# Performance work log

Measured on AMD Instinct MI355X. Metric: run time of the kernel, lower is better.

The kernel has to match this reference:

```python
"""Hybrid bidirectional encoder trunk: interleaved chunked gMLP spatial-gating layers and FNet-style grouped Fourier mixing layers, each followed by a dense SwiGLU FFN.

Inputs:  x_prompt (BATCH, SEQ, D_MODEL), x_sample (DEC_BATCH, DEC_SEQ, D_MODEL), plus the shared weights.
Outputs: (y_prompt (BATCH, SEQ, D_MODEL), y_sample (DEC_BATCH, DEC_SEQ, D_MODEL)).
Layer i uses token mixer (i mod 2): 0 -> chunked gMLP spatial gating, 1 -> grouped 2-D Fourier mixing.
"""
import jax, jax.numpy as jnp
from jax import lax

D_MODEL = 4096
BATCH = 8
SEQ = 2048
DEPTH = 2
DEC_BATCH = 2
DEC_SEQ = 4096

N_MIXERS = 2
N_A_LAYERS = (DEPTH + 1) // 2
N_B_LAYERS = DEPTH // 2
CHUNK = 128
D_U = D_MODEL
A_HEADS = 32
A_HEAD_DIM = D_U // A_HEADS
B_GROUPS = 8
B_GROUP_DIM = D_MODEL // B_GROUPS
D_FF = -(-8 * D_MODEL // (3 * 256)) * 256
EPS = 1e-6


def rmsnorm(x, g):
    xf = x.astype(jnp.float32)
    r = lax.rsqrt(jnp.mean(xf * xf, axis=-1, keepdims=True) + EPS)
    return (xf * r * g.astype(jnp.float32)).astype(x.dtype)


def layernorm(x, g, b):
    xf = x.astype(jnp.float32)
    mu = jnp.mean(xf, axis=-1, keepdims=True)
    xc = xf - mu
    r = lax.rsqrt(jnp.mean(xc * xc, axis=-1, keepdims=True) + EPS)
    return (xc * r * g.astype(jnp.float32) + b.astype(jnp.float32)).astype(x.dtype)


def gmlp_mixer(h, w_in, ln_g, ln_b, w_s, b_s, w_out):
    B, S, _ = h.shape
    z = jax.nn.gelu(h @ w_in)
    u, v = jnp.split(z, 2, axis=-1)
    v = layernorm(v, ln_g, ln_b)
    v = v.reshape(B, S // CHUNK, CHUNK, A_HEADS, A_HEAD_DIM)
    s = jnp.einsum('hpq,bcqhd->bcphd', w_s, v) + jnp.transpose(b_s)[None, None, :, :, None]
    s = s.reshape(B, S, D_U)
    return (u * s) @ w_out


def fourier_mixer(h, w_out):
    B, S, D = h.shape
    hf = h.astype(jnp.float32).reshape(B, S, B_GROUPS, B_GROUP_DIM)
    y = jnp.fft.fft2(hf, axes=(1, 3), norm='ortho').real
    y = y.astype(h.dtype).reshape(B, S, D)
    return y @ w_out


def swiglu(h, w_gate, w_up, w_down):
    return (jax.nn.silu(h @ w_gate) * (h @ w_up)) @ w_down


def trunk(x, a_norm_g, a_w_in, a_ln_g, a_ln_b, a_w_s, a_b_s, a_w_out,
          b_norm_g, b_w_out, ffn_norm_g, ffn_w_gate, ffn_w_up, ffn_w_down, final_norm_g):
    for i in range(DEPTH):
        j = i // N_MIXERS
        if i % N_MIXERS == 0:
            x = x + gmlp_mixer(rmsnorm(x, a_norm_g[j]), a_w_in[j], a_ln_g[j], a_ln_b[j],
                               a_w_s[j], a_b_s[j], a_w_out[j])
        else:
            x = x + fourier_mixer(rmsnorm(x, b_norm_g[j]), b_w_out[j])
        x = x + swiglu(rmsnorm(x, ffn_norm_g[i]), ffn_w_gate[i], ffn_w_up[i], ffn_w_down[i])
    return rmsnorm(x, final_norm_g)


def setup_inputs(seed: int = 0) -> dict:
    key = jax.random.key(seed)
    ks = jax.random.split(key, 20)

    def nrm(k, shape, scale):
        return jax.random.normal(k, shape, jnp.float32) * scale

    return {
        "x_prompt": nrm(ks[0], (BATCH, SEQ, D_MODEL), 1.0),
        "x_sample": nrm(ks[1], (DEC_BATCH, DEC_SEQ, D_MODEL), 1.0),
        "a_norm_g": 1.0 + nrm(ks[2], (N_A_LAYERS, D_MODEL), 0.02),
        "a_w_in": nrm(ks[3], (N_A_LAYERS, D_MODEL, 2 * D_U), D_MODEL ** -0.5),
        "a_ln_g": 1.0 + nrm(ks[4], (N_A_LAYERS, D_U), 0.02),
        "a_ln_b": nrm(ks[5], (N_A_LAYERS, D_U), 0.02),
        "a_w_s": nrm(ks[6], (N_A_LAYERS, A_HEADS, CHUNK, CHUNK), CHUNK ** -0.5),
        "a_b_s": 1.0 + nrm(ks[7], (N_A_LAYERS, A_HEADS, CHUNK), 0.02),
        "a_w_out": nrm(ks[8], (N_A_LAYERS, D_U, D_MODEL), D_U ** -0.5),
        "b_norm_g": 1.0 + nrm(ks[9], (N_B_LAYERS, D_MODEL), 0.02),
        "b_w_out": nrm(ks[10], (N_B_LAYERS, D_MODEL, D_MODEL), D_MODEL ** -0.5),
        "ffn_norm_g": 1.0 + nrm(ks[11], (DEPTH, D_MODEL), 0.02),
        "ffn_w_gate": nrm(ks[12], (DEPTH, D_MODEL, D_FF), D_MODEL ** -0.5),
        "ffn_w_up": nrm(ks[13], (DEPTH, D_MODEL, D_FF), D_MODEL ** -0.5),
        "ffn_w_down": nrm(ks[14], (DEPTH, D_FF, D_MODEL), D_FF ** -0.5),
        "final_norm_g": 1.0 + nrm(ks[15], (D_MODEL,), 0.02),
    }


def reference(x_prompt, x_sample, a_norm_g, a_w_in, a_ln_g, a_ln_b, a_w_s, a_b_s, a_w_out,
              b_norm_g, b_w_out, ffn_norm_g, ffn_w_gate, ffn_w_up, ffn_w_down, final_norm_g):
    y_prompt = trunk(x_prompt, a_norm_g, a_w_in, a_ln_g, a_ln_b, a_w_s, a_b_s, a_w_out,
                     b_norm_g, b_w_out, ffn_norm_g, ffn_w_gate, ffn_w_up, ffn_w_down, final_norm_g)
    y_sample = trunk(x_sample, a_norm_g, a_w_in, a_ln_g, a_ln_b, a_w_s, a_b_s, a_w_out,
                     b_norm_g, b_w_out, ffn_norm_g, ffn_w_gate, ffn_w_up, ffn_w_down, final_norm_g)
    return (y_prompt, y_sample)
```

## Files before the change

### kernel.hip

```cpp
#include <hip/hip_runtime.h>
#include <cstdio>
#include <cstdint>

#ifndef MK_N_LAUNCHES
#define MK_N_LAUNCHES 1
#endif

namespace pg8 {
#define PG8_LAS __attribute__((address_space(3)))
typedef unsigned short bf16_t;
typedef short bf16x8 __attribute__((ext_vector_type(8)));
typedef float f32x4 __attribute__((ext_vector_type(4)));
typedef float f32x2 __attribute__((ext_vector_type(2)));
typedef unsigned u32x4 __attribute__((ext_vector_type(4)));
typedef unsigned u32x2 __attribute__((ext_vector_type(2)));
constexpr int BM = 256, BK = 64, HALF = 128, HTB = HALF * BK * 2  , STAGE_BYTES = 8 * HTB, NXCD = 8, WGM = 8;

__host__ __device__ __forceinline__ int lds_byte(int r, int c) { const int st = (r >> 4) * 2 + (c >> 5), rr = r & 15, cc = c & 31, ob = rr * 64 + cc * 2; return st * 1024 + (ob ^ (((ob >> 9) & 1) << 5)); }
__host__ __device__ __forceinline__ void stage_rc(int b, int& R, int& C) { const int st = b / 1024, sb = b % 1024, swz = sb ^ (((sb >> 9) & 1) << 5); R = (st >> 1) * 16 + swz / 64; C = (st & 1) * 32 + (swz % 64) / 2; }
__host__ __device__ __forceinline__ int perm32(int rho) { const int n = rho >> 4, i = rho & 15; return 8 * (i >> 2) + 4 * n + (i & 3); }

struct Unit { int pm, pn, aux; };
struct Gemm { const bf16_t* A; const bf16_t* Bt; int lda, ldb, K; size_t a_aux, b_aux; };

struct Order {
    int nM, nN, per, nwg, G, c;
    __device__ __forceinline__ void init(int nM_, int nN_, int nAux_, int G_, int c_) { nM = nM_; nN = nN_; per = nM_ * nN_; nwg = per * nAux_; G = G_; c = c_; }
    __device__ __forceinline__ bool next(int i, Unit& u) const {
        const long L = (long)i * G + c; if (L >= nwg) return false;
        int wgid = (int)L; { const int q = nwg / NXCD, r = nwg % NXCD, xcd = wgid % NXCD, off = wgid / NXCD; wgid = (xcd < r ? xcd * (q + 1) : r * (q + 1) + (xcd - r) * q) + off; }
        u.aux = wgid / per; const int w = wgid - u.aux * per;
        const int nig = WGM * nN, gid = w / nig, fm = gid * WGM, gsz = (nM - fm) < WGM ? (nM - fm) : WGM;
        u.pm = fm + ((w % nig) % gsz); u.pn = (w % nig) / gsz; return true;
    }
};

__device__ __forceinline__ unsigned cvt_pk_bf16(float lo, float hi) { unsigned r; asm volatile("v_cvt_pk_bf16_f32 %0, %1, %2" : "=v"(r) : "v"(lo), "v"(hi)); return r; }
__device__ __forceinline__ u32x4 pack8(const f32x4 v0, const f32x4 v1) { u32x4 w; w.x = cvt_pk_bf16(v0[0], v0[1]); w.y = cvt_pk_bf16(v0[2], v0[3]); w.z = cvt_pk_bf16(v1[0], v1[1]); w.w = cvt_pk_bf16(v1[2], v1[3]); return w; }
__device__ __forceinline__ f32x2 gelu_tanh_pk(f32x2 x) {
    const f32x2 x2 = x * x, u = x * (x2 * 0.0356774081f + 0.7978845608f), t = u * (-2.885390082f);
    f32x2 e; e.x = __builtin_amdgcn_exp2f(t.x); e.y = __builtin_amdgcn_exp2f(t.y);
    const f32x2 d = e + 1.0f; f32x2 r; r.x = __builtin_amdgcn_rcpf(d.x); r.y = __builtin_amdgcn_rcpf(d.y);
    return x * r;
}
__device__ __forceinline__ f32x4 gelu4(const f32x4 v) { const f32x2 a = gelu_tanh_pk((f32x2){v[0], v[1]}), b = gelu_tanh_pk((f32x2){v[2], v[3]}); return (f32x4){a.x, a.y, b.x, b.y}; }
__device__ __forceinline__ f32x2 swiglu_pk(f32x2 g, f32x2 u) {
    const f32x2 t = g * (-1.4426950409f); f32x2 e; e.x = __builtin_amdgcn_exp2f(t.x); e.y = __builtin_amdgcn_exp2f(t.y);
    const f32x2 d = e + 1.0f; f32x2 r; r.x = __builtin_amdgcn_rcpf(d.x); r.y = __builtin_amdgcn_rcpf(d.y);
    return g * r * u;
}
__device__ __forceinline__ f32x4 swiglu4(const f32x4 g, const f32x4 u) { const f32x2 a = swiglu_pk((f32x2){g[0], g[1]}, (f32x2){u[0], u[1]}), b = swiglu_pk((f32x2){g[2], g[3]}, (f32x2){u[2], u[3]}); return (f32x4){a.x, a.y, b.x, b.y}; }

template <int RS_MODE> __device__ __forceinline__ float row_scale(const float* rs, int row) { const float v = rs[row]; return RS_MODE == 0 ? v : 1.0f / sqrtf(v * (1.0f / 4096.0f) + 1e-6f); }

template <int RS_MODE> struct EpiGelu {
    static constexpr bool PERM = true;
    bf16_t* O; int ldc; const float* rs;
    __device__ __forceinline__ void operator()(const f32x4 (&acc)[2][2][4][2], const Unit& u, int wr, int wc, int fr, int fq) const {
        const int row0 = u.pm * BM + wr * 64 + fr, col0 = u.pn * BM + wc * 32 + 8 * fq;
        float r[2][4];
#pragma unroll
        for (int ai = 0; ai < 2; ++ai)
#pragma unroll
            for (int m = 0; m < 4; ++m) r[ai][m] = row_scale<RS_MODE>(rs, row0 + ai * HALF + m * 16);
#pragma unroll
        for (int ai = 0; ai < 2; ++ai)
#pragma unroll
            for (int m = 0; m < 4; ++m) { bf16_t* rowp = O + (size_t)(row0 + ai * HALF + m * 16) * ldc + col0;
#pragma unroll
                for (int bj = 0; bj < 2; ++bj) *(u32x4*)(rowp + bj * HALF) = pack8(gelu4(acc[ai][bj][m][0] * r[ai][m]), gelu4(acc[ai][bj][m][1] * r[ai][m])); }
    }
};
template <int RS_MODE> struct EpiSwiglu {
    static constexpr bool PERM = true;
    bf16_t* O; int ldc; const float* rs;
    __device__ __forceinline__ void operator()(const f32x4 (&acc)[2][2][4][2], const Unit& u, int wr, int wc, int fr, int fq) const {
        const int row0 = u.pm * BM + wr * 64 + fr, col0 = u.pn * HALF + wc * 32 + 8 * fq;
        float r[2][4];
#pragma unroll
        for (int ai = 0; ai < 2; ++ai)
#pragma unroll
            for (int m = 0; m < 4; ++m) r[ai][m] = row_scale<RS_MODE>(rs, row0 + ai * HALF + m * 16);
#pragma unroll
        for (int ai = 0; ai < 2; ++ai)
#pragma unroll
            for (int m = 0; m < 4; ++m) { bf16_t* rowp = O + (size_t)(row0 + ai * HALF + m * 16) * ldc + col0; const float rr = r[ai][m];
                *(u32x4*)rowp = pack8(swiglu4(acc[ai][0][m][0] * rr, acc[ai][1][m][0] * rr), swiglu4(acc[ai][0][m][1] * rr, acc[ai][1][m][1] * rr)); }
    }
};
struct EpiScale {
    static constexpr bool PERM = true;
    bf16_t* O; int ldc; float scale; int aux_rows;
    __device__ __forceinline__ void operator()(const f32x4 (&acc)[2][2][4][2], const Unit& u, int wr, int wc, int fr, int fq) const {
        const int row0 = u.aux * aux_rows + u.pm * BM + wr * 64 + fr, col0 = u.pn * BM + wc * 32 + 8 * fq;
#pragma unroll
        for (int ai = 0; ai < 2; ++ai)
#pragma unroll
            for (int m = 0; m < 4; ++m) { bf16_t* rowp = O + (size_t)(row0 + ai * HALF + m * 16) * ldc + col0;
#pragma unroll
                for (int bj = 0; bj < 2; ++bj) *(u32x4*)(rowp + bj * HALF) = pack8(acc[ai][bj][m][0] * scale, acc[ai][bj][m][1] * scale); }
    }
};
template <bool WRITE_XN> struct EpiRes {
    static constexpr bool PERM = false;
    const float* base0; const float* base1; int split_pm; float* out; int ldc; bf16_t* xn; float* ss;
    __device__ __forceinline__ void operator()(const f32x4 (&acc)[2][2][4][2], const Unit& u, int wr, int wc, int fr, int fq) const {
        const float* bp = (u.pm < split_pm) ? base0 + (size_t)u.pm * BM * ldc : base1 + (size_t)(u.pm - split_pm) * BM * ldc;
        float* op = out + (size_t)u.pm * BM * ldc; bf16_t* xp = xn + (size_t)u.pm * BM * ldc;
        const int col0 = u.pn * BM + wc * 32 + 4 * fq;
#pragma unroll
        for (int ai = 0; ai < 2; ++ai) {
            f32x4 bs[4][2][2];
#pragma unroll
            for (int m = 0; m < 4; ++m) { const size_t off = (size_t)(ai * HALF + wr * 64 + m * 16 + fr) * ldc + col0;
#pragma unroll
                for (int bj = 0; bj < 2; ++bj)
#pragma unroll
                    for (int n = 0; n < 2; ++n) bs[m][bj][n] = *(const f32x4*)(bp + off + bj * HALF + n * 16); }
#pragma unroll
            for (int m = 0; m < 4; ++m) { const int rt = ai * HALF + wr * 64 + m * 16 + fr; const size_t off = (size_t)rt * ldc + col0; float s = 0.f;
#pragma unroll
                for (int bj = 0; bj < 2; ++bj)
#pragma unroll
                    for (int n = 0; n < 2; ++n) { const f32x4 o = bs[m][bj][n] + acc[ai][bj][m][n]; *(f32x4*)(op + off + bj * HALF + n * 16) = o;
                        s += (o[0] * o[0] + o[1] * o[1]) + (o[2] * o[2] + o[3] * o[3]);
                        if (WRITE_XN) { u32x2 w; w.x = cvt_pk_bf16(o[0], o[1]); w.y = cvt_pk_bf16(o[2], o[3]); *(u32x2*)(xp + off + bj * HALF + n * 16) = w; } }
                s += __shfl_xor(s, 16); s += __shfl_xor(s, 32);
                if (fq == 0) (void)__hip_atomic_fetch_add(ss + u.pm * BM + rt, s, __ATOMIC_RELAXED, __HIP_MEMORY_SCOPE_AGENT); }
            asm volatile("" ::: "memory");
        }
    }
};
struct EpiFourA {
    static constexpr bool PERM = true;
    bf16_t* T; int n_prompt, s_prompt, s_sample; const float* ss;
    __device__ __forceinline__ void operator()(const f32x4 (&acc)[2][2][4][2], const Unit& u, int wr, int wc, int fr, int fq) const {
        const int t0 = u.pn * BM; int S, tokbase;
        if (t0 < n_prompt) { S = s_prompt; tokbase = t0 & ~(s_prompt - 1); } else { S = s_sample; tokbase = n_prompt + ((t0 - n_prompt) & ~(s_sample - 1)); }
        const int s0 = t0 - tokbase + wc * 32 + 8 * fq, r0 = u.pm * BM + wr * 64 + fr;
        bf16_t* base = T + (size_t)tokbase * 8192 + s0;
        f32x4 rc[2][2];
#pragma unroll
        for (int bj = 0; bj < 2; ++bj)
#pragma unroll
            for (int n = 0; n < 2; ++n) { const f32x4 v = *(const f32x4*)(ss + tokbase + s0 + bj * HALF + 4 * n);
#pragma unroll
                for (int j = 0; j < 4; ++j) rc[bj][n][j] = 1.0f / sqrtf(v[j] * (1.0f / 4096.0f) + 1e-6f); }
#pragma unroll
        for (int ai = 0; ai < 2; ++ai)
#pragma unroll
            for (int m = 0; m < 4; ++m) { const int r = r0 + ai * HALF + m * 16, k2 = r & 511, cs = r >> 9;
                bf16_t* p = base + (size_t)(u.aux * 512 + k2) * (size_t)(2 * S) + (size_t)cs * S;
#pragma unroll
                for (int bj = 0; bj < 2; ++bj) *(u32x4*)(p + bj * HALF) = pack8(acc[ai][bj][m][0] * rc[bj][0], acc[ai][bj][m][1] * rc[bj][1]); }
    }
};

template <class Epi, bool ALIGN_EPI = true>
__device__ __forceinline__ void gemm_phase(PG8_LAS unsigned char* lds, const Gemm g, const Order& S, const Epi& E) {
    const int tid = threadIdx.x, wid = __builtin_amdgcn_readfirstlane(tid >> 6), lane = tid & 63, wr = wid >> 2, wc = wid & 3, fr = lane & 15, fq = lane >> 4;
    const int K = g.K, nt = K / BK;
    unsigned voffA[2], voffB[2];
#pragma unroll
    for (int i = 0; i < 2; ++i) { int R, C; stage_rc(tid * 16 + i * 8192, R, C); const int Rb = Epi::PERM ? ((R & ~31) + perm32(R & 31)) : R;
        voffA[i] = (unsigned)(R * g.lda + C) * 2u; voffB[i] = (unsigned)(Rb * g.ldb + C) * 2u; }
    const size_t kstep = (size_t)(BK * 2);
    const size_t hsA = (size_t)HALF * g.lda * 2, hsB = (size_t)HALF * g.ldb * 2;
    const unsigned ldsw = (unsigned)wid * 1024u;
    const int aoff = lds_byte(wr * 64 + fr, fq * 8), boff = lds_byte(wc * 32 + fr, fq * 8);
#define PG8_SA(b, h) (((b) * 2 + (h)) * HTB)
#define PG8_SB(b, h) ((4 + (b) * 2 + (h)) * HTB)
#define PG8_STAGE(bufoff, gbase, voff) do { _Pragma("unroll") for (int _i = 0; _i < 2; ++_i) \
        __builtin_amdgcn_global_load_lds((const unsigned*)((const char*)(gbase) + (voff)[_i]), (PG8_LAS unsigned*)(lds + (bufoff) + ldsw + _i * 8192), 16, 0, 0); } while (0)
#define PG8_LDA(dst, b, h) do { _Pragma("unroll") for (int m = 0; m < 4; ++m) _Pragma("unroll") for (int k = 0; k < 2; ++k) dst[m][k] = *(const PG8_LAS bf16x8*)(lds + PG8_SA(b, h) + aoff + m * 2048 + k * 1024); } while (0)
#define PG8_LDB(dst, b, h) do { _Pragma("unroll") for (int n = 0; n < 2; ++n) _Pragma("unroll") for (int k = 0; k < 2; ++k) dst[n][k] = *(const PG8_LAS bf16x8*)(lds + PG8_SB(b, h) + boff + n * 2048 + k * 1024); } while (0)
#define PG8_MMA(ai, bj, At, Bt) do { __builtin_amdgcn_s_setprio(1); _Pragma("unroll") for (int m = 0; m < 4; ++m) _Pragma("unroll") for (int n = 0; n < 2; ++n) _Pragma("unroll") for (int k = 0; k < 2; ++k) \
        acc[ai][bj][m][n] = __builtin_amdgcn_mfma_f32_16x16x32_bf16(Bt[n][k], At[m][k], acc[ai][bj][m][n], 0, 0, 0); __builtin_amdgcn_s_setprio(0); } while (0)
#define PG8_WAIT_V(n) asm volatile("s_waitcnt vmcnt(" #n ")" ::: "memory")
#define PG8_WAIT_L(n) asm volatile("s_waitcnt lgkmcnt(" #n ")" ::: "memory")
#define PG8_BAR __builtin_amdgcn_s_barrier()
#define PG8_SCHED __builtin_amdgcn_sched_barrier(0)
#define PG8_APTR(u) ((const char*)g.A + ((size_t)(u).pm * BM * g.lda + (size_t)(u).aux * g.a_aux) * 2)
#define PG8_BPTR(u) ((const char*)g.Bt + ((size_t)(u).pn * BM * g.ldb + (size_t)(u).aux * g.b_aux) * 2)
    Unit cur, nxt; int ui = 0;
    if (!S.next(0, cur)) return;
    f32x4 acc[2][2][4][2];
#pragma unroll
    for (int a = 0; a < 2; ++a)
#pragma unroll
        for (int b = 0; b < 2; ++b)
#pragma unroll
            for (int m = 0; m < 4; ++m)
#pragma unroll
                for (int n = 0; n < 2; ++n) acc[a][b][m][n] = (f32x4){0.f, 0.f, 0.f, 0.f};
    bf16x8 At[4][2], B0[2][2], B1[2][2];
    const char* cA = PG8_APTR(cur); const char* cB = PG8_BPTR(cur);
    PG8_STAGE(PG8_SB(0, 0), cB, voffB); PG8_STAGE(PG8_SB(0, 1), cB + hsB, voffB); PG8_STAGE(PG8_SA(0, 0), cA, voffA); PG8_STAGE(PG8_SA(0, 1), cA + hsA, voffA);
    if (wr == 1) PG8_BAR;
    PG8_WAIT_V(2); PG8_BAR;
    PG8_STAGE(PG8_SB(1, 0), cB + kstep, voffB); PG8_STAGE(PG8_SA(1, 0), cA + kstep, voffA); PG8_STAGE(PG8_SB(1, 1), cB + hsB + kstep, voffB);
    PG8_WAIT_V(6); PG8_BAR;
    for (;;) {
        const bool has_next = S.next(ui + 1, nxt);
        const char* nA = has_next ? PG8_APTR(nxt) : cA; const char* nB = has_next ? PG8_BPTR(nxt) : cB;
        for (int t = 0; t < nt; t += 2) {
            const bool last = (t == nt - 2);
            const char* a1 = cA + (size_t)(t + 1) * kstep;
            const char* a2 = last ? nA : cA + (size_t)(t + 2) * kstep; const char* b2 = last ? nB : cB + (size_t)(t + 2) * kstep;
            const char* a3 = a2 + kstep; const char* b3 = b2 + kstep;
            PG8_LDB(B0, 0, 0); PG8_LDB(B1, 0, 1); PG8_SCHED; PG8_LDA(At, 0, 0); PG8_STAGE(PG8_SA(1, 1), a1 + hsA, voffA);
            PG8_WAIT_V(8); PG8_WAIT_L(0); PG8_BAR; PG8_MMA(0, 0, At, B0); PG8_MMA(0, 1, At, B1); PG8_BAR; PG8_SCHED;
            PG8_LDA(At, 0, 1); PG8_STAGE(PG8_SB(0, 0), b2, voffB); PG8_STAGE(PG8_SB(0, 1), b2 + hsB, voffB); PG8_STAGE(PG8_SA(0, 0), a2, voffA);
            PG8_WAIT_V(8); PG8_WAIT_L(0); PG8_BAR; PG8_MMA(1, 0, At, B0); PG8_MMA(1, 1, At, B1); PG8_BAR; PG8_SCHED;
            PG8_LDB(B0, 1, 0); PG8_LDB(B1, 1, 1); PG8_SCHED; PG8_LDA(At, 1, 0); PG8_STAGE(PG8_SA(0, 1), a2 + hsA, voffA);
            PG8_WAIT_V(8); PG8_WAIT_L(0); PG8_BAR; PG8_MMA(0, 0, At, B0); PG8_MMA(0, 1, At, B1); PG8_BAR; PG8_SCHED;
            PG8_LDA(At, 1, 1); PG8_STAGE(PG8_SB(1, 0), b3, voffB); PG8_STAGE(PG8_SB(1, 1), b3 + hsB, voffB); PG8_STAGE(PG8_SA(1, 0), a3, voffA);
            PG8_WAIT_V(8); PG8_WAIT_L(0); PG8_BAR; PG8_MMA(1, 0, At, B0); PG8_MMA(1, 1, At, B1); PG8_BAR; PG8_SCHED;
        }
        if constexpr (ALIGN_EPI) { if (wr == 0) PG8_BAR; }
        E(acc, cur, wr, wc, fr, fq);
        if (!has_next) break;
#pragma unroll
        for (int a = 0; a < 2; ++a)
#pragma unroll
            for (int b = 0; b < 2; ++b)
#pragma unroll
                for (int m = 0; m < 4; ++m)
#pragma unroll
                    for (int n = 0; n < 2; ++n) acc[a][b][m][n] = (f32x4){0.f, 0.f, 0.f, 0.f};
        cur = nxt; cA = nA; cB = nB; ++ui;
        if constexpr (ALIGN_EPI) { if (wr == 1) PG8_BAR; }
    }
    PG8_WAIT_V(0);
    if constexpr (!ALIGN_EPI) { if (wr == 0) PG8_BAR; }
    PG8_BAR;
#undef PG8_SA
#undef PG8_SB
#undef PG8_STAGE
#undef PG8_LDA
#undef PG8_LDB
#undef PG8_MMA
#undef PG8_WAIT_V
#undef PG8_WAIT_L
#undef PG8_BAR
#undef PG8_SCHED
#undef PG8_APTR
#undef PG8_BPTR
}
}

constexpr int NWAVES = 8;
constexpr int DM = 4096, DFF = 11008, NB_P = 8, S_P = 2048, NB_S = 2, S_S = 4096;
constexpr int M_P = NB_P * S_P, M_S = NB_S * S_S, MT = M_P + M_S;
constexpr int NHEAD = 32, CHUNK = 128, HD = 128, NGRP = 8, GD = 512;
constexpr float EPS = 1e-6f;
constexpr int N_PHASES = 12;
constexpr int N_LAUNCHES = MK_N_LAUNCHES;
static_assert(N_LAUNCHES == 1 || N_LAUNCHES == N_PHASES, "MK_N_LAUNCHES must be 1 or 12");

constexpr size_t MiB = 1u << 20;
constexpr size_t WS_CTL = 0, CTL_ZERO_BYTES = 1 * MiB;
constexpr size_t WS_WIN = 1 * MiB;
constexpr size_t WS_WOA = WS_WIN + (size_t)2 * DM * DM * 2;
constexpr size_t WS_WOB = WS_WOA + (size_t)DM * DM * 2;
constexpr size_t WS_WGU = WS_WOB + (size_t)DM * DM * 2;
constexpr size_t WGU_BYTES = (size_t)2 * DFF * DM * 2;
constexpr size_t WS_WD = WS_WGU + 2 * WGU_BYTES;
constexpr size_t WD_BYTES = (size_t)DM * DFF * 2;
constexpr size_t WS_WSB = WS_WD + 2 * WD_BYTES;
constexpr size_t WS_D512 = WS_WSB + 1 * MiB;
constexpr size_t WS_ADP = WS_D512 + 8 * MiB;
constexpr size_t WS_ADS = WS_ADP + (size_t)S_P * 2 * S_P * 2;
constexpr size_t WS_XN = WS_ADS + (size_t)S_S * 2 * S_S * 2;
constexpr size_t WS_XN2 = WS_XN + (size_t)MT * DM * 2;
constexpr size_t WS_BIG = WS_XN2 + (size_t)MT * DM * 2;
constexpr size_t WS_END = WS_BIG + (size_t)MT * DFF * 2;
static_assert(WS_WSB % 256 == 0 && WS_XN % 256 == 0 && WS_BIG % 256 == 0, "alignment");
constexpr int CW_TMO = 0;
constexpr int CW_BAR = 4096;
constexpr int CW_R0 = 16384;
constexpr int CW_SS = CW_R0 + MT;
static_assert((size_t)(CW_SS + 4 * MT) * 4 <= CTL_ZERO_BYTES, "control words inside the memset region");

constexpr int RING_OFF = 0, RING_BYTES = 131072;
constexpr int LDSCTL_OFF = RING_BYTES, MISC_OFF = LDSCTL_OFF + 320;
constexpr int LDS_BYTES = 147456;

#define GAS __attribute__((address_space(1)))
#define LAS __attribute__((address_space(3)))
typedef unsigned short bf16;
typedef unsigned v4u __attribute__((ext_vector_type(4)));
typedef unsigned v2u __attribute__((ext_vector_type(2)));
typedef float f32x4 __attribute__((ext_vector_type(4)));
typedef short bf16x8 __attribute__((ext_vector_type(8)));
typedef GAS unsigned gu32;
#define RLX_AGENT __ATOMIC_RELAXED, __HIP_MEMORY_SCOPE_AGENT
__device__ __forceinline__ unsigned pk2(float lo, float hi) { return pg8::cvt_pk_bf16(lo, hi); }
__device__ __forceinline__ float bf_lo(unsigned w) { return __uint_as_float(w << 16); }
__device__ __forceinline__ float bf_hi(unsigned w) { return __uint_as_float(w & 0xffff0000u); }

#define XB_TMO      128
#define XB_XCNT(j)  (256  + 64 * (j))
#define XB_XSUB(j)  (1280 + 64 * (j))
#define XB_XGEN(j)  (2304 + 64 * (j))
#define XB_TOP      3328
#define XB_TOPGEN   3392
#define XCD_BAR_WORDS 3456
#define XB_SPIN_CAP (1u << 18)

__device__ __forceinline__ unsigned xb_ld(unsigned* p)              { return __hip_atomic_load(p, __ATOMIC_RELAXED, __HIP_MEMORY_SCOPE_AGENT); }
__device__ __forceinline__ unsigned xb_add(unsigned* p, unsigned v) { return __hip_atomic_fetch_add(p, v, __ATOMIC_RELAXED, __HIP_MEMORY_SCOPE_AGENT); }
__device__ __forceinline__ unsigned xb_xcc_id() { return (unsigned)__builtin_amdgcn_s_getreg((3 << 11) | 20) & 0xFu; }
#define XB_SPIN(cond, bar) do { unsigned _sp = 0; while (cond) { __builtin_amdgcn_s_sleep(1); \
    if ((++_sp & 255u) == 0u) { if (xb_ld(&(bar)[XB_TMO])) break; if (_sp > XB_SPIN_CAP) { atomicAdd(&(bar)[XB_TMO], 1u); break; } } } } while (0)

struct XcdBarrier {
    unsigned* bar; unsigned x;
    volatile LAS unsigned* st;
};
__device__ __forceinline__ XcdBarrier xcd_barrier_post(unsigned* bar, volatile LAS unsigned* st) {
    XcdBarrier b; b.bar = bar; b.x = xb_xcc_id(); b.st = st;
    if (threadIdx.x == 0) (void)xb_add(&bar[XB_XCNT(b.x)], 1u);
    return b;
}
__device__ __forceinline__ void xcd_barrier_complete(unsigned* bar, unsigned x, unsigned& nloc, unsigned& nx) {
    const unsigned G = gridDim.x * gridDim.y * gridDim.z;
    unsigned sum, cnt, mine, sp = 0u;
    for (;;) {
        sum = 0u; cnt = 0u; mine = 0u;
#pragma unroll
        for (unsigned j = 0; j < 16; ++j) { const unsigned c = xb_ld(&bar[XB_XCNT(j)]); sum += c; cnt += (c > 0u) ? 1u : 0u; mine = (j == x) ? c : mine; }
        if (sum == G) break;
        __builtin_amdgcn_s_sleep(1);
        if ((++sp & 255u) == 0u) { if (xb_ld(&bar[XB_TMO])) break; if (sp > XB_SPIN_CAP) { atomicAdd(&bar[XB_TMO], 1u); break; } }
    }
    nloc = mine > 0u ? mine : 1u; nx = cnt > 0u ? cnt : 1u;
}
__device__ __forceinline__ void xcd_barrier(const XcdBarrier& b) {
    asm volatile("s_waitcnt vmcnt(0)" ::: "memory");
    __syncthreads();
    if (threadIdx.x == 0) {
        unsigned* bar = b.bar;
        __builtin_amdgcn_s_waitcnt(0);
        unsigned nloc = b.st[0], nx = b.st[1];
        if (nloc == 0u) { xcd_barrier_complete(bar, b.x, nloc, nx); b.st[0] = nloc; b.st[1] = nx; }
        const unsigned old = xb_add(&bar[XB_XSUB(b.x)], 1u);
        const unsigned gen = old / nloc;
        if (old + 1u == (gen + 1u) * nloc) {
            __builtin_amdgcn_fence(__ATOMIC_RELEASE, "agent");
            asm volatile("s_waitcnt vmcnt(0)" ::: "memory");
            const unsigned og = xb_add(&bar[XB_TOP], 1u);
            const unsigned tg = og / nx;
            if (og + 1u == (tg + 1u) * nx) xb_add(&bar[XB_TOPGEN], 1u);
            else XB_SPIN(xb_ld(&bar[XB_TOPGEN]) == tg, bar);
            __builtin_amdgcn_fence(__ATOMIC_ACQUIRE, "agent");
            xb_add(&bar[XB_XGEN(b.x)], 1u);
            asm volatile("s_waitcnt vmcnt(0)" ::: "memory");
        } else {
            XB_SPIN(xb_ld(&bar[XB_XGEN(b.x)]) == gen, bar);
            __builtin_amdgcn_fence(__ATOMIC_ACQUIRE, "agent");
            asm volatile("s_waitcnt vmcnt(0)" ::: "memory");
        }
    }
    __syncthreads();
}

struct Args { const float* in[16]; float* out; unsigned char* ws; int ph_lo, ph_hi; };
struct Frame {
    LAS unsigned char* lds;
    int tid, lane, wave, vcu, G;
};
__device__ __forceinline__ float wave_sum(float v) {
#pragma unroll
    for (int o = 1; o < 64; o <<= 1) v += __shfl_xor(v, o);
    return v;
}

__device__ __forceinline__ void p0_transpose_item(const float* W, int K, int N, bf16* WT, int mode, const float* gain, LAS float* scr, int item, int lane) {
    const int nblk = N / 32, kb = item / nblk, nb = item - kb * nblk, k0 = 64 * kb, n0 = 32 * nb;
#pragma unroll 8
    for (int i = 0; i < 32; ++i) { const int kk = 2 * i + (lane >> 5); const float gk = gain ? gain[k0 + kk] : 1.0f; scr[kk * 33 + (lane & 31)] = W[(size_t)(k0 + kk) * N + n0 + (lane & 31)] * gk; }
    asm volatile("s_waitcnt lgkmcnt(0)" ::: "memory");
    const int c = lane & 7;
    const int drow0 = (mode == 0) ? n0 : ((n0 >> 7) * 256 + (n0 & 127) + (mode == 2 ? 128 : 0));
#pragma unroll
    for (int j = 0; j < 4; ++j) { const int n = (lane >> 3) + 8 * j; const LAS float* sp = scr + (8 * c) * 33 + n;
        v4u o; o.x = pk2(sp[0 * 33], sp[1 * 33]); o.y = pk2(sp[2 * 33], sp[3 * 33]); o.z = pk2(sp[4 * 33], sp[5 * 33]); o.w = pk2(sp[6 * 33], sp[7 * 33]);
        *(v4u*)(WT + (size_t)(drow0 + n) * K + k0 + 8 * c) = o; }
    asm volatile("s_waitcnt lgkmcnt(0)" ::: "memory");
}

__device__ __forceinline__ void p0_prologue(const Frame& F, const Args& a) {
    unsigned char* ws = a.ws;
    LAS float* scr = (LAS float*)(F.lds + RING_OFF + F.wave * 16384);
    const int gw = F.vcu * NWAVES + F.wave, NGW = F.G * NWAVES;
    constexpr int I_IN = (DM / 64) * (2 * DM / 32), I_O = (DM / 64) * (DM / 32), I_GU = (DM / 64) * (DFF / 32), I_D = (DFF / 64) * (DM / 32);
    constexpr int NITEMS = I_IN + 2 * I_O + 4 * I_GU + 2 * I_D;
    for (int it = gw; it < NITEMS; it += NGW) {
        int r = it;
        if (r < I_IN) { p0_transpose_item(a.in[3], DM, 2 * DM, (bf16*)(ws + WS_WIN), 0, a.in[2], scr, r, F.lane); continue; } r -= I_IN;
        if (r < I_O) { p0_transpose_item(a.in[8], DM, DM, (bf16*)(ws + WS_WOA), 0, nullptr, scr, r, F.lane); continue; } r -= I_O;
        if (r < I_O) { p0_transpose_item(a.in[10], DM, DM, (bf16*)(ws + WS_WOB), 0, nullptr, scr, r, F.lane); continue; } r -= I_O;
        if (r < 4 * I_GU) { const int q = r / I_GU, l = q >> 1, up = q & 1; r -= q * I_GU;
            p0_transpose_item(a.in[up ? 13 : 12] + (size_t)l * DM * DFF, DM, DFF, (bf16*)(ws + WS_WGU + (size_t)l * WGU_BYTES), 1 + up, a.in[11] + l * DM, scr, r, F.lane); continue; } r -= 4 * I_GU;
        { const int l = r / I_D; r -= l * I_D; p0_transpose_item(a.in[14] + (size_t)l * DFF * DM, DFF, DM, (bf16*)(ws + WS_WD + (size_t)l * WD_BYTES), 0, nullptr, scr, r, F.lane); }
    }
    const int gt = (F.vcu * NWAVES + F.wave) * 64 + F.lane, NGT = F.G * NWAVES * 64;
    for (int i = gt; i < NHEAD * CHUNK * CHUNK / 8; i += NGT) { const f32x4 x0 = ((const f32x4*)a.in[6])[2 * i], x1 = ((const f32x4*)a.in[6])[2 * i + 1];
        v4u o; o.x = pk2(x0.x, x0.y); o.y = pk2(x0.z, x0.w); o.z = pk2(x1.x, x1.y); o.w = pk2(x1.z, x1.w); ((v4u*)(ws + WS_WSB))[i] = o; }
    for (int i = gt; i < NGRP * 1024 * 512 / 8; i += NGT) { const int g = i >> 16, r = (i >> 6) & 1023, c0 = (i & 63) * 8, k2 = r & 511, cs = r >> 9; float v[8];
        const f32x4 g0 = *(const f32x4*)(a.in[9] + g * GD + c0), g1 = *(const f32x4*)(a.in[9] + g * GD + c0 + 4);
#pragma unroll
        for (int j = 0; j < 8; ++j) { const int idx = (k2 * (c0 + j)) & 511; float sn, cn; sincospif((float)idx * (2.0f / 512.0f), &sn, &cn); v[j] = (cs ? sn : cn) * (j < 4 ? g0[j & 3] : g1[j & 3]); }
        v4u o; o.x = pk2(v[0], v[1]); o.y = pk2(v[2], v[3]); o.z = pk2(v[4], v[5]); o.w = pk2(v[6], v[7]); ((v4u*)(ws + WS_D512))[i] = o; }
#pragma unroll
    for (int which = 0; which < 2; ++which) {
        const int S = which ? S_S : S_P, lg = which ? 12 : 11; bf16* AD = (bf16*)(ws + (which ? WS_ADS : WS_ADP)); const float inv = 2.0f / (float)S;
        for (int i = gt; i < S * S / 8; i += NGT) { const int k1 = i >> (lg - 3), s0 = (i & ((S >> 3) - 1)) * 8; float cv[8], sv[8];
#pragma unroll
            for (int j = 0; j < 8; ++j) { const int idx = (k1 * (s0 + j)) & (S - 1); float sn, cn; sincospif((float)idx * inv, &sn, &cn); cv[j] = cn; sv[j] = -sn; }
            v4u oc, os; oc.x = pk2(cv[0], cv[1]); oc.y = pk2(cv[2], cv[3]); oc.z = pk2(cv[4], cv[5]); oc.w = pk2(cv[6], cv[7]);
            os.x = pk2(sv[0], sv[1]); os.y = pk2(sv[2], sv[3]); os.z = pk2(sv[4], sv[5]); os.w = pk2(sv[6], sv[7]);
            *(v4u*)(AD + (size_t)k1 * 2 * S + s0) = oc; *(v4u*)(AD + (size_t)k1 * 2 * S + S + s0) = os; }
    }
    { bf16* XN = (bf16*)(ws + WS_XN); float* R0 = (float*)(ws + WS_CTL) + CW_R0;
      for (int m = gw; m < MT; m += NGW) {
        const float* xrow = (m < M_P) ? a.in[0] + (size_t)m * DM : a.in[1] + (size_t)(m - M_P) * DM;
        const f32x4* xr = (const f32x4*)xrow + F.lane; v2u* o = (v2u*)(XN + (size_t)m * DM) + F.lane; float sq = 0.f;
#pragma unroll
        for (int j = 0; j < 16; ++j) { const f32x4 v = xr[64 * j]; sq += (v.x * v.x + v.y * v.y) + (v.z * v.z + v.w * v.w); v2u w; w.x = pk2(v.x, v.y); w.y = pk2(v.z, v.w); o[64 * j] = w; }
        sq = wave_sum(sq);
        if (F.lane == 0) R0[m] = 1.0f / sqrtf(sq * (1.0f / DM) + EPS); } }
}

__device__ __forceinline__ void gate_phase(const Frame& F, const Args& a) {
    const bf16* Z = (const bf16*)(a.ws + WS_BIG); bf16* Gout = (bf16*)(a.ws + WS_XN2); const bf16* WSB = (const bf16*)(a.ws + WS_WSB);
    const float* ln_g = a.in[4]; const float* ln_b = a.in[5]; const float* b_s = a.in[7];
    LAS float* st = (LAS float*)(F.lds + RING_OFF);
    LAS bf16* Vt = (LAS bf16*)(F.lds + RING_OFF + 4096);
    constexpr int VP = 136;
    const int t = F.tid, lane = F.lane, w = F.wave, fr = lane & 15, fq = lane >> 4;
    for (int unit = F.vcu; unit < (MT / CHUNK) * 4; unit += F.G) {
        const int chunk = unit >> 2, hg = unit & 3, r0 = chunk * CHUNK;
        for (int rr = 0; rr < 16; ++rr) { const int q = 16 * w + rr;
            const v4u* vr = (const v4u*)(Z + (size_t)(r0 + q) * (2 * DM) + DM) + lane; v4u raw[8]; float s = 0.f;
#pragma unroll
            for (int j = 0; j < 8; ++j) { raw[j] = vr[64 * j]; s += (bf_lo(raw[j].x) + bf_hi(raw[j].x)) + (bf_lo(raw[j].y) + bf_hi(raw[j].y)) + (bf_lo(raw[j].z) + bf_hi(raw[j].z)) + (bf_lo(raw[j].w) + bf_hi(raw[j].w)); }
            const float mean = wave_sum(s) * (1.0f / DM); float s2 = 0.f;
#pragma unroll
            for (int j = 0; j < 8; ++j) {
#pragma unroll
                for (int e = 0; e < 4; ++e) { const float d0 = bf_lo(raw[j][e]) - mean, d1 = bf_hi(raw[j][e]) - mean; s2 += d0 * d0 + d1 * d1; } }
            const float rstd = 1.0f / sqrtf(wave_sum(s2) * (1.0f / DM) + EPS);
            if (lane == 0) { st[2 * q] = mean; st[2 * q + 1] = rstd; } }
        __syncthreads();
        for (int hh = 0; hh < 8; ++hh) { const int h = hg * 8 + hh;
            { const int q = t >> 2, cs = (t & 3) * 32; const float mean = st[2 * q], rstd = st[2 * q + 1];
              const v4u* src = (const v4u*)(Z + (size_t)(r0 + q) * (2 * DM) + DM + h * HD + cs);
              const f32x4* gp = (const f32x4*)(ln_g + h * HD + cs); const f32x4* bp = (const f32x4*)(ln_b + h * HD + cs);
#pragma unroll
              for (int i = 0; i < 4; ++i) { const v4u raw = src[i]; const f32x4 g0 = gp[2 * i], g1 = gp[2 * i + 1], b0 = bp[2 * i], b1 = bp[2 * i + 1];
                  float y[8];
                  y[0] = (bf_lo(raw.x) - mean) * rstd * g0.x + b0.x; y[1] = (bf_hi(raw.x) - mean) * rstd * g0.y + b0.y; y[2] = (bf_lo(raw.y) - mean) * rstd * g0.z + b0.z; y[3] = (bf_hi(raw.y) - mean) * rstd * g0.w + b0.w;
                  y[4] = (bf_lo(raw.z) - mean) * rstd * g1.x + b1.x; y[5] = (bf_hi(raw.z) - mean) * rstd * g1.y + b1.y; y[6] = (bf_lo(raw.w) - mean) * rstd * g1.z + b1.z; y[7] = (bf_hi(raw.w) - mean) * rstd * g1.w + b1.w;
#pragma unroll
                  for (int e = 0; e < 8; e += 2) { const unsigned pk = pk2(y[e], y[e + 1]); Vt[(cs + 8 * i + e) * VP + q] = (bf16)(pk & 0xffffu); Vt[(cs + 8 * i + e + 1) * VP + q] = (bf16)(pk >> 16); } } }
            __syncthreads();
            const int p = 16 * w + fr;
            bf16x8 af[4];
#pragma unroll
            for (int ks = 0; ks < 4; ++ks) af[ks] = *(const bf16x8*)(WSB + ((size_t)h * CHUNK + p) * CHUNK + 32 * ks + 8 * fq);
            const float bias = b_s[h * CHUNK + p];
#pragma unroll
            for (int ct = 0; ct < 8; ++ct) { f32x4 acc = (f32x4){0.f, 0.f, 0.f, 0.f};
#pragma unroll
                for (int ks = 0; ks < 4; ++ks) { const bf16x8 bfr = *(const LAS bf16x8*)(Vt + (16 * ct + fr) * VP + 32 * ks + 8 * fq); acc = __builtin_amdgcn_mfma_f32_16x16x32_bf16(bfr, af[ks], acc, 0, 0, 0); }
                const int c = 16 * ct + 4 * fq;
                const v2u uu = *(const v2u*)(Z + (size_t)(r0 + p) * (2 * DM) + h * HD + c);
                v2u o; o.x = pk2(bf_lo(uu.x) * (acc[0] + bias), bf_hi(uu.x) * (acc[1] + bias)); o.y = pk2(bf_lo(uu.y) * (acc[2] + bias), bf_hi(uu.y) * (acc[3] + bias));
                *(v2u*)(Gout + (size_t)(r0 + p) * DM + h * HD + c) = o; }
            __syncthreads();
        }
    }
}

__global__ void __launch_bounds__(NWAVES * 64, 2) mega_fwd(Args args) {
    extern __shared__ __attribute__((aligned(16))) unsigned char lds_raw[];
    Frame F;
    F.lds = (LAS unsigned char*)lds_raw;
    F.tid = threadIdx.x; F.lane = F.tid & 63; F.wave = __builtin_amdgcn_readfirstlane(F.tid >> 6);
    F.G = gridDim.x; { const int bx = blockIdx.x; F.vcu = (F.G % 8 == 0) ? (bx % 8) * (F.G / 8) + bx / 8 : bx; }
    unsigned char* ws = args.ws;
    gu32* ctl = (gu32*)(ws + WS_CTL);
    volatile LAS unsigned* MISC = (volatile LAS unsigned*)(F.lds + MISC_OFF);
    for (int u = F.tid; u < (LDS_BYTES - LDSCTL_OFF) / 4; u += NWAVES * 64) ((LAS unsigned*)(F.lds + LDSCTL_OFF))[u] = 0u;
    __syncthreads();
    XcdBarrier bar; bar.bar = (unsigned*)(ctl + CW_BAR); bar.x = 0; bar.st = nullptr;
    if (N_LAUNCHES == 1) bar = xcd_barrier_post((unsigned*)(ctl + CW_BAR), MISC + 8);
    const int lo = args.ph_lo, hi = args.ph_hi;
#define IN(k) (lo <= (k) && (k) < hi)
#define SEAM(k) do { if (IN(k) && IN((k) + 1)) xcd_barrier(bar); } while (0)
    LAS unsigned char* ring = F.lds + RING_OFF;
    const int bx = (int)blockIdx.x;
    bf16* XN = (bf16*)(ws + WS_XN); bf16* XN2 = (bf16*)(ws + WS_XN2); bf16* BIG = (bf16*)(ws + WS_BIG);
    const float* xp = args.in[0]; const float* xs = args.in[1];
    float* R0 = (float*)(ws + WS_CTL) + CW_R0; float* SS = (float*)(ws + WS_CTL) + CW_SS;
    typedef pg8::EpiRes<true> EpiResX; typedef pg8::EpiRes<false> EpiResL;

    if (IN(0)) { p0_prologue(F, args); } SEAM(0);
    if (IN(1)) { pg8::Gemm g{XN, (const bf16*)(ws + WS_WIN), DM, DM, DM, 0, 0}; pg8::Order S; S.init(MT / 256, 2 * DM / 256, 1, F.G, bx);
        pg8::EpiGelu<0> E{BIG, 2 * DM, R0}; pg8::gemm_phase<pg8::EpiGelu<0>>(ring, g, S, E); } SEAM(1);
    if (IN(2)) { gate_phase(F, args); } SEAM(2);
    if (IN(3)) { pg8::Gemm g{XN2, (const bf16*)(ws + WS_WOA), DM, DM, DM, 0, 0}; pg8::Order S; S.init(MT / 256, DM / 256, 1, F.G, bx);
        EpiResX E{xp, xs, M_P / 256, args.out, DM, XN, SS}; pg8::gemm_phase<EpiResX>(ring, g, S, E); } SEAM(3);
    if (IN(4)) { pg8::Gemm g{XN, (const bf16*)(ws + WS_WGU), DM, DM, DM, 0, 0}; pg8::Order S; S.init(MT / 256, 2 * DFF / 256, 1, F.G, bx);
        pg8::EpiSwiglu<1> E{BIG, DFF, SS}; pg8::gemm_phase<pg8::EpiSwiglu<1>>(ring, g, S, E); } SEAM(4);
    if (IN(5)) { pg8::Gemm g{BIG, (const bf16*)(ws + WS_WD), DFF, DFF, DFF, 0, 0}; pg8::Order S; S.init(MT / 256, DM / 256, 1, F.G, bx);
        EpiResX E{args.out, args.out, 1 << 30, args.out, DM, XN, SS + MT}; pg8::gemm_phase<EpiResX>(ring, g, S, E); } SEAM(5);
    if (IN(6)) { pg8::Gemm g{(const bf16*)(ws + WS_D512), XN, GD, DM, GD, (size_t)1024 * GD, (size_t)GD}; pg8::Order S; S.init(1024 / 256, MT / 256, NGRP, F.G, bx);
        pg8::EpiFourA E{BIG, M_P, S_P, S_S, SS + MT}; pg8::gemm_phase<pg8::EpiFourA>(ring, g, S, E); } SEAM(6);
    if (IN(7)) {
        { pg8::Gemm g{(const bf16*)(ws + WS_ADP), BIG, 2 * S_P, 2 * S_P, 2 * S_P, 0, (size_t)S_P * 8192}; pg8::Order S; S.init(S_P / 256, DM / 256, NB_P, F.G, bx);
          pg8::EpiScale E{XN2, DM, 0.0009765625f  , S_P}; pg8::gemm_phase<pg8::EpiScale>(ring, g, S, E); }
        { pg8::Gemm g{(const bf16*)(ws + WS_ADS), BIG + (size_t)M_P * 8192, 2 * S_S, 2 * S_S, 2 * S_S, 0, (size_t)S_S * 8192}; pg8::Order S; S.init(S_S / 256, DM / 256, NB_S, F.G, bx);
          pg8::EpiScale E{XN2 + (size_t)M_P * DM, DM, 0.00069053396600248784f  , S_S}; pg8::gemm_phase<pg8::EpiScale>(ring, g, S, E); }
    } SEAM(7);
    if (IN(8)) { pg8::Gemm g{XN2, (const bf16*)(ws + WS_WOB), DM, DM, DM, 0, 0}; pg8::Order S; S.init(MT / 256, DM / 256, 1, F.G, bx);
        EpiResX E{args.out, args.out, 1 << 30, args.out, DM, XN, SS + 2 * MT}; pg8::gemm_phase<EpiResX>(ring, g, S, E); } SEAM(8);
    if (IN(9)) { pg8::Gemm g{XN, (const bf16*)(ws + WS_WGU + WGU_BYTES), DM, DM, DM, 0, 0}; pg8::Order S; S.init(MT / 256, 2 * DFF / 256, 1, F.G, bx);
        pg8::EpiSwiglu<1> E{BIG, DFF, SS + 2 * MT}; pg8::gemm_phase<pg8::EpiSwiglu<1>>(ring, g, S, E); } SEAM(9);
    if (IN(10)) { pg8::Gemm g{BIG, (const bf16*)(ws + WS_WD + WD_BYTES), DFF, DFF, DFF, 0, 0}; pg8::Order S; S.init(MT / 256, DM / 256, 1, F.G, bx);
        EpiResL E{args.out, args.out, 1 << 30, args.out, DM, nullptr, SS + 3 * MT}; pg8::gemm_phase<EpiResL>(ring, g, S, E); } SEAM(10);
    if (IN(11)) {
        const bool bad = (N_LAUNCHES == 1) && __hip_atomic_load((unsigned*)(ctl + CW_BAR) + XB_TMO, RLX_AGENT) != 0u;
        const int gw = F.vcu * NWAVES + F.wave, NGW = F.G * NWAVES; const f32x4* gr = (const f32x4*)args.in[15] + F.lane;
        for (int m = gw; m < MT; m += NGW) { f32x4* o = (f32x4*)(args.out + (size_t)m * DM) + F.lane;
            float r = 1.0f / sqrtf(SS[3 * MT + m] * (1.0f / DM) + EPS); if (bad) r = __builtin_nanf("");
#pragma unroll
            for (int j = 0; j < 16; ++j) o[64 * j] = o[64 * j] * r * gr[64 * j]; }
    }
#undef IN
#undef SEAM
}

extern "C" void kernel_launch(void* const* d_in, const int* in_sizes, int n_in, void* d_out, int out_size, void* d_ws, size_t ws_size, hipStream_t stream) {
    static int grid = 0;
    if (grid == 0) {
        if (n_in != 16 || in_sizes[0] != M_P * DM || in_sizes[1] != M_S * DM || out_size != MT * DM || ws_size < WS_END) {
            fprintf(stderr, "kernel_launch: unexpected shapes (n_in %d, out %d, ws %zu, need %zu); nothing launched\n", n_in, out_size, ws_size, (size_t)WS_END); grid = -1; return; }
        int dev = 0, cus = 0, per_cu = 0;
        if (hipGetDevice(&dev) != hipSuccess || hipDeviceGetAttribute(&cus, hipDeviceAttributeMultiprocessorCount, dev) != hipSuccess) { grid = -1; return; }
        if (hipFuncSetAttribute((const void*)mega_fwd, hipFuncAttributeMaxDynamicSharedMemorySize, LDS_BYTES) != hipSuccess) { fprintf(stderr, "kernel_launch: hipFuncSetAttribute failed\n"); grid = -1; return; }
        if (hipOccupancyMaxActiveBlocksPerMultiprocessor(&per_cu, (const void*)mega_fwd, NWAVES * 64, LDS_BYTES) != hipSuccess || per_cu < 1)
            fprintf(stderr, "kernel_launch: note: occupancy query reports %d workgroups per CU\n", per_cu);
        (void)hipGetLastError();
        grid = cus;
    }
    if (grid < 0) return;
    if (hipMemsetAsync((char*)d_ws + WS_CTL, 0, CTL_ZERO_BYTES, stream) != hipSuccess) return;
    Args a{};
    for (int i = 0; i < 16; ++i) a.in[i] = (const float*)d_in[i];
    a.out = (float*)d_out; a.ws = (unsigned char*)d_ws;
    for (int li = 0; li < N_LAUNCHES; ++li) {
        a.ph_lo = (N_LAUNCHES == 1) ? 0 : li; a.ph_hi = (N_LAUNCHES == 1) ? N_PHASES : li + 1;
        hipLaunchKernelGGL(mega_fwd, dim3(grid), dim3(NWAVES * 64), LDS_BYTES, stream, a);
        const hipError_t le = hipPeekAtLastError();
        if (le != hipSuccess) { fprintf(stderr, "kernel_launch: launch %d failed: %s\n", li, hipGetErrorName(le)); break; }
    }
}
```

Baseline: 15.91 ms.

## Tile-blocked weight layout, explicit rmsnorm phases, and Hermitian-folded Fourier GEMMs

Weights are pre-transposed into a 256x64 tile-blocked layout, and the GEMM gets per-operand tile and k-step strides so it can read them. The fused row-sum-of-squares atomics in the residual epilogues are replaced by separate rmsnorm phases that write normalized bf16 activations directly. The Fourier path switches to a folded layout with padded K (S+256) and its own work order. This removes the XN2 buffer and the per-row scale work in epilogues, at the cost of extra full-activation passes and phase barriers.

Result: faster. 14.83 ms (-6.8%).

```diff
diff --git a/kernel.hip b/kernel.hip
--- a/kernel.hip
+++ b/kernel.hip
@@ -13,7 +13,6 @@
 typedef float f32x4 __attribute__((ext_vector_type(4)));
 typedef float f32x2 __attribute__((ext_vector_type(2)));
 typedef unsigned u32x4 __attribute__((ext_vector_type(4)));
-typedef unsigned u32x2 __attribute__((ext_vector_type(2)));
 constexpr int BM = 256, BK = 64, HALF = 128, HTB = HALF * BK * 2  , STAGE_BYTES = 8 * HTB, NXCD = 8, WGM = 8;
 
 __host__ __device__ __forceinline__ int lds_byte(int r, int c) { const int st = (r >> 4) * 2 + (c >> 5), rr = r & 15, cc = c & 31, ob = rr * 64 + cc * 2; return st * 1024 + (ob ^ (((ob >> 9) & 1) << 5)); }
@@ -21,7 +20,7 @@
 __host__ __device__ __forceinline__ int perm32(int rho) { const int n = rho >> 4, i = rho & 15; return 8 * (i >> 2) + 4 * n + (i & 3); }
 
 struct Unit { int pm, pn, aux; };
-struct Gemm { const bf16_t* A; const bf16_t* Bt; int lda, ldb, K; size_t a_aux, b_aux; };
+struct Gemm { const bf16_t* A; const bf16_t* Bt; int lda, ldb, K; size_t a_aux, b_aux; size_t a_tile, b_tile; int ksA, ksB; };
 
 struct Order {
     int nM, nN, per, nwg, G, c;
@@ -51,41 +50,29 @@
 }
 __device__ __forceinline__ f32x4 swiglu4(const f32x4 g, const f32x4 u) { const f32x2 a = swiglu_pk((f32x2){g[0], g[1]}, (f32x2){u[0], u[1]}), b = swiglu_pk((f32x2){g[2], g[3]}, (f32x2){u[2], u[3]}); return (f32x4){a.x, a.y, b.x, b.y}; }
 
-template <int RS_MODE> __device__ __forceinline__ float row_scale(const float* rs, int row) { const float v = rs[row]; return RS_MODE == 0 ? v : 1.0f / sqrtf(v * (1.0f / 4096.0f) + 1e-6f); }
-
-template <int RS_MODE> struct EpiGelu {
+struct EpiGelu {
     static constexpr bool PERM = true;
-    bf16_t* O; int ldc; const float* rs;
+    bf16_t* O; int ldc;
     __device__ __forceinline__ void operator()(const f32x4 (&acc)[2][2][4][2], const Unit& u, int wr, int wc, int fr, int fq) const {
         const int row0 = u.pm * BM + wr * 64 + fr, col0 = u.pn * BM + wc * 32 + 8 * fq;
-        float r[2][4];
 #pragma unroll
         for (int ai = 0; ai < 2; ++ai)
 #pragma unroll
-            for (int m = 0; m < 4; ++m) r[ai][m] = row_scale<RS_MODE>(rs, row0 + ai * HALF + m * 16);
-#pragma unroll
-        for (int ai = 0; ai < 2; ++ai)
-#pragma unroll
             for (int m = 0; m < 4; ++m) { bf16_t* rowp = O + (size_t)(row0 + ai * HALF + m * 16) * ldc + col0;
 #pragma unroll
-                for (int bj = 0; bj < 2; ++bj) *(u32x4*)(rowp + bj * HALF) = pack8(gelu4(acc[ai][bj][m][0] * r[ai][m]), gelu4(acc[ai][bj][m][1] * r[ai][m])); }
-    }
-};
-template <int RS_MODE> struct EpiSwiglu {
+                for (int bj = 0; bj < 2; ++bj) *(u32x4*)(rowp + bj * HALF) = pack8(gelu4(acc[ai][bj][m][0]), gelu4(acc[ai][bj][m][1])); }
+    }
+};
+struct EpiSwiglu {
     static constexpr bool PERM = true;
-    bf16_t* O; int ldc; const float* rs;
+    bf16_t* O; int ldc;
     __device__ __forceinline__ void operator()(const f32x4 (&acc)[2][2][4][2], const Unit& u, int wr, int wc, int fr, int fq) const {
         const int row0 = u.pm * BM + wr * 64 + fr, col0 = u.pn * HALF + wc * 32 + 8 * fq;
-        float r[2][4];
 #pragma unroll
         for (int ai = 0; ai < 2; ++ai)
 #pragma unroll
-            for (int m = 0; m < 4; ++m) r[ai][m] = row_scale<RS_MODE>(rs, row0 + ai * HALF + m * 16);
-#pragma unroll
-        for (int ai = 0; ai < 2; ++ai)
-#pragma unroll
-            for (int m = 0; m < 4; ++m) { bf16_t* rowp = O + (size_t)(row0 + ai * HALF + m * 16) * ldc + col0; const float rr = r[ai][m];
-                *(u32x4*)rowp = pack8(swiglu4(acc[ai][0][m][0] * rr, acc[ai][1][m][0] * rr), swiglu4(acc[ai][0][m][1] * rr, acc[ai][1][m][1] * rr)); }
+            for (int m = 0; m < 4; ++m) { bf16_t* rowp = O + (size_t)(row0 + ai * HALF + m * 16) * ldc + col0;
+                *(u32x4*)rowp = pack8(swiglu4(acc[ai][0][m][0], acc[ai][1][m][0]), swiglu4(acc[ai][0][m][1], acc[ai][1][m][1])); }
     }
 };
 struct EpiScale {
@@ -101,70 +88,64 @@
                 for (int bj = 0; bj < 2; ++bj) *(u32x4*)(rowp + bj * HALF) = pack8(acc[ai][bj][m][0] * scale, acc[ai][bj][m][1] * scale); }
     }
 };
-template <bool WRITE_XN> struct EpiRes {
+struct EpiRes {
     static constexpr bool PERM = false;
-    const float* base0; const float* base1; int split_pm; float* out; int ldc; bf16_t* xn; float* ss;
+    const float* base0; const float* base1; int split_pm; float* out; int ldc;
     __device__ __forceinline__ void operator()(const f32x4 (&acc)[2][2][4][2], const Unit& u, int wr, int wc, int fr, int fq) const {
         const float* bp = (u.pm < split_pm) ? base0 + (size_t)u.pm * BM * ldc : base1 + (size_t)(u.pm - split_pm) * BM * ldc;
-        float* op = out + (size_t)u.pm * BM * ldc; bf16_t* xp = xn + (size_t)u.pm * BM * ldc;
+        float* op = out + (size_t)u.pm * BM * ldc;
         const int col0 = u.pn * BM + wc * 32 + 4 * fq;
 #pragma unroll
-        for (int ai = 0; ai < 2; ++ai) {
-            f32x4 bs[4][2][2];
+        for (int ai = 0; ai < 2; ++ai)
 #pragma unroll
             for (int m = 0; m < 4; ++m) { const size_t off = (size_t)(ai * HALF + wr * 64 + m * 16 + fr) * ldc + col0;
 #pragma unroll
                 for (int bj = 0; bj < 2; ++bj)
 #pragma unroll
-                    for (int n = 0; n < 2; ++n) bs[m][bj][n] = *(const f32x4*)(bp + off + bj * HALF + n * 16); }
-#pragma unroll
-            for (int m = 0; m < 4; ++m) { const int rt = ai * HALF + wr * 64 + m * 16 + fr; const size_t off = (size_t)rt * ldc + col0; float s = 0.f;
-#pragma unroll
-                for (int bj = 0; bj < 2; ++bj)
-#pragma unroll
-                    for (int n = 0; n < 2; ++n) { const f32x4 o = bs[m][bj][n] + acc[ai][bj][m][n]; *(f32x4*)(op + off + bj * HALF + n * 16) = o;
-                        s += (o[0] * o[0] + o[1] * o[1]) + (o[2] * o[2] + o[3] * o[3]);
-                        if (WRITE_XN) { u32x2 w; w.x = cvt_pk_bf16(o[0], o[1]); w.y = cvt_pk_bf16(o[2], o[3]); *(u32x2*)(xp + off + bj * HALF + n * 16) = w; } }
-                s += __shfl_xor(s, 16); s += __shfl_xor(s, 32);
-                if (fq == 0) (void)__hip_atomic_fetch_add(ss + u.pm * BM + rt, s, __ATOMIC_RELAXED, __HIP_MEMORY_SCOPE_AGENT); }
-            asm volatile("" ::: "memory");
-        }
+                    for (int n = 0; n < 2; ++n) { const f32x4 bs = *(const f32x4*)(bp + off + bj * HALF + n * 16); *(f32x4*)(op + off + bj * HALF + n * 16) = bs + acc[ai][bj][m][n]; }
+                asm volatile("" ::: "memory"); }
+    }
+};
+struct FoldGeom { int ntp, tpp, tps, kpp, kps, nbp; };
+struct OrderFour {
+    int ntile, nwg, G, c; FoldGeom fg;
+    __device__ __forceinline__ void init(int ntile_, int ngrp, int G_, int c_, FoldGeom fg_) { ntile = ntile_; nwg = ntile_ * 2 * ngrp; G = G_; c = c_; fg = fg_; }
+    __device__ __forceinline__ bool next(int i, Unit& u) const {
+        const long L = (long)i * G + c; if (L >= nwg) return false;
+        int wgid = (int)L; { const int q = nwg / NXCD, r = nwg % NXCD, xcd = wgid % NXCD, off = wgid / NXCD; wgid = (xcd < r ? xcd * (q + 1) : r * (q + 1) + (xcd - r) * q) + off; }
+        const int per = ntile * 2; u.aux = wgid / per; const int w = wgid - u.aux * per, ft = w >> 1;
+        const bool ho = (ft < fg.ntp) ? ((ft % fg.tpp) >= (fg.tpp + 1) / 2) : (((ft - fg.ntp) % fg.tps) >= (fg.tps + 1) / 2);
+        u.pm = (w & 1) + (ho ? 2 : 0); u.pn = ft; return true;
     }
 };
 struct EpiFourA {
     static constexpr bool PERM = true;
-    bf16_t* T; int n_prompt, s_prompt, s_sample; const float* ss;
+    bf16_t* T; FoldGeom fg;
     __device__ __forceinline__ void operator()(const f32x4 (&acc)[2][2][4][2], const Unit& u, int wr, int wc, int fr, int fq) const {
-        const int t0 = u.pn * BM; int S, tokbase;
-        if (t0 < n_prompt) { S = s_prompt; tokbase = t0 & ~(s_prompt - 1); } else { S = s_sample; tokbase = n_prompt + ((t0 - n_prompt) & ~(s_sample - 1)); }
-        const int s0 = t0 - tokbase + wc * 32 + 8 * fq, r0 = u.pm * BM + wr * 64 + fr;
-        bf16_t* base = T + (size_t)tokbase * 8192 + s0;
-        f32x4 rc[2][2];
-#pragma unroll
-        for (int bj = 0; bj < 2; ++bj)
-#pragma unroll
-            for (int n = 0; n < 2; ++n) { const f32x4 v = *(const f32x4*)(ss + tokbase + s0 + bj * HALF + 4 * n);
-#pragma unroll
-                for (int j = 0; j < 4; ++j) rc[bj][n][j] = 1.0f / sqrtf(v[j] * (1.0f / 4096.0f) + 1e-6f); }
+        const int ft = u.pn; int KP, tt; size_t tb;
+        if (ft < fg.ntp) { const int b = ft / fg.tpp; tt = ft - b * fg.tpp; KP = fg.kpp; tb = (size_t)b * 4096 * fg.kpp; }
+        else { const int b = (ft - fg.ntp) / fg.tps; tt = (ft - fg.ntp) - b * fg.tps; KP = fg.kps; tb = (size_t)fg.nbp * 4096 * fg.kpp + (size_t)b * 4096 * fg.kps; }
+        const int j0 = tt * BM + wc * 32 + 8 * fq, r0 = u.pm * BM + wr * 64 + fr;
+        bf16_t* base = T + tb + j0;
 #pragma unroll
         for (int ai = 0; ai < 2; ++ai)
 #pragma unroll
-            for (int m = 0; m < 4; ++m) { const int r = r0 + ai * HALF + m * 16, k2 = r & 511, cs = r >> 9;
-                bf16_t* p = base + (size_t)(u.aux * 512 + k2) * (size_t)(2 * S) + (size_t)cs * S;
-#pragma unroll
-                for (int bj = 0; bj < 2; ++bj) *(u32x4*)(p + bj * HALF) = pack8(acc[ai][bj][m][0] * rc[bj][0], acc[ai][bj][m][1] * rc[bj][1]); }
-    }
-};
-
-template <class Epi, bool ALIGN_EPI = true>
-__device__ __forceinline__ void gemm_phase(PG8_LAS unsigned char* lds, const Gemm g, const Order& S, const Epi& E) {
+            for (int m = 0; m < 4; ++m) { const int k2 = (r0 + ai * HALF + m * 16) & 511;
+                bf16_t* p = base + (size_t)(u.aux * 512 + k2) * (size_t)KP;
+#pragma unroll
+                for (int bj = 0; bj < 2; ++bj) *(u32x4*)(p + bj * HALF) = pack8(acc[ai][bj][m][0], acc[ai][bj][m][1]); }
+    }
+};
+
+template <class Epi, class Sched = Order, bool ALIGN_EPI = true>
+__device__ __forceinline__ void gemm_phase(PG8_LAS unsigned char* lds, const Gemm g, const Sched& S, const Epi& E) {
     const int tid = threadIdx.x, wid = __builtin_amdgcn_readfirstlane(tid >> 6), lane = tid & 63, wr = wid >> 2, wc = wid & 3, fr = lane & 15, fq = lane >> 4;
     const int K = g.K, nt = K / BK;
     unsigned voffA[2], voffB[2];
 #pragma unroll
     for (int i = 0; i < 2; ++i) { int R, C; stage_rc(tid * 16 + i * 8192, R, C); const int Rb = Epi::PERM ? ((R & ~31) + perm32(R & 31)) : R;
         voffA[i] = (unsigned)(R * g.lda + C) * 2u; voffB[i] = (unsigned)(Rb * g.ldb + C) * 2u; }
-    const size_t kstep = (size_t)(BK * 2);
+    const size_t ksA = (size_t)g.ksA, ksB = (size_t)g.ksB;
     const size_t hsA = (size_t)HALF * g.lda * 2, hsB = (size_t)HALF * g.ldb * 2;
     const unsigned ldsw = (unsigned)wid * 1024u;
     const int aoff = lds_byte(wr * 64 + fr, fq * 8), boff = lds_byte(wc * 32 + fr, fq * 8);
@@ -180,8 +161,8 @@
 #define PG8_WAIT_L(n) asm volatile("s_waitcnt lgkmcnt(" #n ")" ::: "memory")
 #define PG8_BAR __builtin_amdgcn_s_barrier()
 #define PG8_SCHED __builtin_amdgcn_sched_barrier(0)
-#define PG8_APTR(u) ((const char*)g.A + ((size_t)(u).pm * BM * g.lda + (size_t)(u).aux * g.a_aux) * 2)
-#define PG8_BPTR(u) ((const char*)g.Bt + ((size_t)(u).pn * BM * g.ldb + (size_t)(u).aux * g.b_aux) * 2)
+#define PG8_APTR(u) ((const char*)g.A + ((size_t)(u).pm * g.a_tile + (size_t)(u).aux * g.a_aux) * 2)
+#define PG8_BPTR(u) ((const char*)g.Bt + ((size_t)(u).pn * g.b_tile + (size_t)(u).aux * g.b_aux) * 2)
     Unit cur, nxt; int ui = 0;
     if (!S.next(0, cur)) return;
     f32x4 acc[2][2][4][2];
@@ -198,16 +179,16 @@
     PG8_STAGE(PG8_SB(0, 0), cB, voffB); PG8_STAGE(PG8_SB(0, 1), cB + hsB, voffB); PG8_STAGE(PG8_SA(0, 0), cA, voffA); PG8_STAGE(PG8_SA(0, 1), cA + hsA, voffA);
     if (wr == 1) PG8_BAR;
     PG8_WAIT_V(2); PG8_BAR;
-    PG8_STAGE(PG8_SB(1, 0), cB + kstep, voffB); PG8_STAGE(PG8_SA(1, 0), cA + kstep, voffA); PG8_STAGE(PG8_SB(1, 1), cB + hsB + kstep, voffB);
+    PG8_STAGE(PG8_SB(1, 0), cB + ksB, voffB); PG8_STAGE(PG8_SA(1, 0), cA + ksA, voffA); PG8_STAGE(PG8_SB(1, 1), cB + hsB + ksB, voffB);
     PG8_WAIT_V(6); PG8_BAR;
     for (;;) {
         const bool has_next = S.next(ui + 1, nxt);
         const char* nA = has_next ? PG8_APTR(nxt) : cA; const char* nB = has_next ? PG8_BPTR(nxt) : cB;
         for (int t = 0; t < nt; t += 2) {
             const bool last = (t == nt - 2);
-            const char* a1 = cA + (size_t)(t + 1) * kstep;
-            const char* a2 = last ? nA : cA + (size_t)(t + 2) * kstep; const char* b2 = last ? nB : cB + (size_t)(t + 2) * kstep;
-            const char* a3 = a2 + kstep; const char* b3 = b2 + kstep;
+            const char* a1 = cA + (size_t)(t + 1) * ksA;
+            const char* a2 = last ? nA : cA + (size_t)(t + 2) * ksA; const char* b2 = last ? nB : cB + (size_t)(t + 2) * ksB;
+            const char* a3 = a2 + ksA; const char* b3 = b2 + ksB;
             PG8_LDB(B0, 0, 0); PG8_LDB(B1, 0, 1); PG8_SCHED; PG8_LDA(At, 0, 0); PG8_STAGE(PG8_SA(1, 1), a1 + hsA, voffA);
             PG8_WAIT_V(8); PG8_WAIT_L(0); PG8_BAR; PG8_MMA(0, 0, At, B0); PG8_MMA(0, 1, At, B1); PG8_BAR; PG8_SCHED;
             PG8_LDA(At, 0, 1); PG8_STAGE(PG8_SB(0, 0), b2, voffB); PG8_STAGE(PG8_SB(0, 1), b2 + hsB, voffB); PG8_STAGE(PG8_SA(0, 0), a2, voffA);
@@ -254,9 +235,11 @@
 constexpr int M_P = NB_P * S_P, M_S = NB_S * S_S, MT = M_P + M_S;
 constexpr int NHEAD = 32, CHUNK = 128, HD = 128, NGRP = 8, GD = 512;
 constexpr float EPS = 1e-6f;
-constexpr int N_PHASES = 12;
+constexpr int KP_P = S_P + 256, KP_S = S_S + 256;
+constexpr int FT_P = KP_P / 256, FT_S = KP_S / 256, NFT = NB_P * FT_P + NB_S * FT_S;
+constexpr int N_PHASES = 15;
 constexpr int N_LAUNCHES = MK_N_LAUNCHES;
-static_assert(N_LAUNCHES == 1 || N_LAUNCHES == N_PHASES, "MK_N_LAUNCHES must be 1 or 12");
+static_assert(N_LAUNCHES == 1 || N_LAUNCHES == N_PHASES, "MK_N_LAUNCHES must be 1 or 15");
 
 constexpr size_t MiB = 1u << 20;
 constexpr size_t WS_CTL = 0, CTL_ZERO_BYTES = 1 * MiB;
@@ -269,18 +252,16 @@
 constexpr size_t WD_BYTES = (size_t)DM * DFF * 2;
 constexpr size_t WS_WSB = WS_WD + 2 * WD_BYTES;
 constexpr size_t WS_D512 = WS_WSB + 1 * MiB;
-constexpr size_t WS_ADP = WS_D512 + 8 * MiB;
+constexpr size_t WS_ADP = WS_D512 + 1 * MiB;
 constexpr size_t WS_ADS = WS_ADP + (size_t)S_P * 2 * S_P * 2;
 constexpr size_t WS_XN = WS_ADS + (size_t)S_S * 2 * S_S * 2;
-constexpr size_t WS_XN2 = WS_XN + (size_t)MT * DM * 2;
-constexpr size_t WS_BIG = WS_XN2 + (size_t)MT * DM * 2;
+constexpr size_t WS_BIG = WS_XN + (size_t)MT * DM * 2;
+constexpr size_t BIG_T_OFF = 256 * MiB;
+static_assert((size_t)NFT * 256 * DM * 2 <= BIG_T_OFF && BIG_T_OFF + ((size_t)NB_P * KP_P + (size_t)NB_S * KP_S) * DM * 2 <= (size_t)MT * DFF * 2, "fold + T inside BIG");
 constexpr size_t WS_END = WS_BIG + (size_t)MT * DFF * 2;
 static_assert(WS_WSB % 256 == 0 && WS_XN % 256 == 0 && WS_BIG % 256 == 0, "alignment");
 constexpr int CW_TMO = 0;
 constexpr int CW_BAR = 4096;
-constexpr int CW_R0 = 16384;
-constexpr int CW_SS = CW_R0 + MT;
-static_assert((size_t)(CW_SS + 4 * MT) * 4 <= CTL_ZERO_BYTES, "control words inside the memset region");
 
 constexpr int RING_OFF = 0, RING_BYTES = 131072;
 constexpr int LDSCTL_OFF = RING_BYTES, MISC_OFF = LDSCTL_OFF + 320;
@@ -376,18 +357,38 @@
     return v;
 }
 
-__device__ __forceinline__ void p0_transpose_item(const float* W, int K, int N, bf16* WT, int mode, const float* gain, LAS float* scr, int item, int lane) {
+__device__ __forceinline__ void p0_transpose_item(const float* W, int K, int N, bf16* WT, int mode, LAS float* scr, int item, int lane) {
     const int nblk = N / 32, kb = item / nblk, nb = item - kb * nblk, k0 = 64 * kb, n0 = 32 * nb;
 #pragma unroll 8
-    for (int i = 0; i < 32; ++i) { const int kk = 2 * i + (lane >> 5); const float gk = gain ? gain[k0 + kk] : 1.0f; scr[kk * 33 + (lane & 31)] = W[(size_t)(k0 + kk) * N + n0 + (lane & 31)] * gk; }
+    for (int i = 0; i < 32; ++i) { const int kk = 2 * i + (lane >> 5); scr[kk * 33 + (lane & 31)] = W[(size_t)(k0 + kk) * N + n0 + (lane & 31)]; }
     asm volatile("s_waitcnt lgkmcnt(0)" ::: "memory");
     const int c = lane & 7;
     const int drow0 = (mode == 0) ? n0 : ((n0 >> 7) * 256 + (n0 & 127) + (mode == 2 ? 128 : 0));
 #pragma unroll
-    for (int j = 0; j < 4; ++j) { const int n = (lane >> 3) + 8 * j; const LAS float* sp = scr + (8 * c) * 33 + n;
-        v4u o; o.x = pk2(sp[0 * 33], sp[1 * 33]); o.y = pk2(sp[2 * 33], sp[3 * 33]); o.z = pk2(sp[4 * 33], sp[5 * 33]); o.w = pk2(sp[6 * 33], sp[7 * 33]);
-        *(v4u*)(WT + (size_t)(drow0 + n) * K + k0 + 8 * c) = o; }
+    for (int j = 0; j < 4; ++j) { const int n = (lane >> 3) + 8 * j; const LAS float* s = scr + (8 * c) * 33 + n;
+        v4u o; o.x = pk2(s[0 * 33], s[1 * 33]); o.y = pk2(s[2 * 33], s[3 * 33]); o.z = pk2(s[4 * 33], s[5 * 33]); o.w = pk2(s[6 * 33], s[7 * 33]);
+        { const int dr = drow0 + n; *(v4u*)(WT + ((size_t)(dr >> 8) * (K >> 6) + (k0 >> 6)) * 16384 + (size_t)(dr & 255) * 64 + 8 * c) = o; } }
     asm volatile("s_waitcnt lgkmcnt(0)" ::: "memory");
+}
+
+template <bool OUT_F32>
+__device__ __forceinline__ void rmsnorm_rows(const Frame& F, const float* src0, const float* src1, int split_row, const float* g, bf16* outb, float* outf) {
+    const int gw = F.vcu * NWAVES + F.wave, NGW = F.G * NWAVES;
+    for (int m = gw; m < MT; m += NGW) {
+        const float* xrow = (m < split_row) ? src0 + (size_t)m * DM : src1 + (size_t)(m - split_row) * DM;
+        const f32x4* xr = (const f32x4*)xrow + F.lane;
+        f32x4 v[16]; float s = 0.f;
+#pragma unroll
+        for (int j = 0; j < 16; ++j) { v[j] = xr[64 * j]; s += (v[j].x * v[j].x + v[j].y * v[j].y) + (v[j].z * v[j].z + v[j].w * v[j].w); }
+        const float r = 1.0f / sqrtf(wave_sum(s) * (1.0f / DM) + EPS);
+        const f32x4* gr = (const f32x4*)g + F.lane;
+        if (OUT_F32) { f32x4* o = (f32x4*)(outf + (size_t)m * DM) + F.lane;
+#pragma unroll
+            for (int j = 0; j < 16; ++j) { const f32x4 gg = gr[64 * j]; o[64 * j] = v[j] * r * gg; } }
+        else { v2u* o = (v2u*)(outb + (size_t)m * DM) + F.lane;
+#pragma unroll
+            for (int j = 0; j < 16; ++j) { const f32x4 gg = gr[64 * j]; const f32x4 y = v[j] * r * gg; v2u w; w.x = pk2(y.x, y.y); w.y = pk2(y.z, y.w); o[64 * j] = w; } }
+    }
 }
 
 __device__ __forceinline__ void p0_prologue(const Frame& F, const Args& a) {
@@ -398,43 +399,36 @@
     constexpr int NITEMS = I_IN + 2 * I_O + 4 * I_GU + 2 * I_D;
     for (int it = gw; it < NITEMS; it += NGW) {
         int r = it;
-        if (r < I_IN) { p0_transpose_item(a.in[3], DM, 2 * DM, (bf16*)(ws + WS_WIN), 0, a.in[2], scr, r, F.lane); continue; } r -= I_IN;
-        if (r < I_O) { p0_transpose_item(a.in[8], DM, DM, (bf16*)(ws + WS_WOA), 0, nullptr, scr, r, F.lane); continue; } r -= I_O;
-        if (r < I_O) { p0_transpose_item(a.in[10], DM, DM, (bf16*)(ws + WS_WOB), 0, nullptr, scr, r, F.lane); continue; } r -= I_O;
+        if (r < I_IN) { p0_transpose_item(a.in[3], DM, 2 * DM, (bf16*)(ws + WS_WIN), 0, scr, r, F.lane); continue; } r -= I_IN;
+        if (r < I_O) { p0_transpose_item(a.in[8], DM, DM, (bf16*)(ws + WS_WOA), 0, scr, r, F.lane); continue; } r -= I_O;
+        if (r < I_O) { p0_transpose_item(a.in[10], DM, DM, (bf16*)(ws + WS_WOB), 0, scr, r, F.lane); continue; } r -= I_O;
         if (r < 4 * I_GU) { const int q = r / I_GU, l = q >> 1, up = q & 1; r -= q * I_GU;
-            p0_transpose_item(a.in[up ? 13 : 12] + (size_t)l * DM * DFF, DM, DFF, (bf16*)(ws + WS_WGU + (size_t)l * WGU_BYTES), 1 + up, a.in[11] + l * DM, scr, r, F.lane); continue; } r -= 4 * I_GU;
-        { const int l = r / I_D; r -= l * I_D; p0_transpose_item(a.in[14] + (size_t)l * DFF * DM, DFF, DM, (bf16*)(ws + WS_WD + (size_t)l * WD_BYTES), 0, nullptr, scr, r, F.lane); }
+            p0_transpose_item(a.in[up ? 13 : 12] + (size_t)l * DM * DFF, DM, DFF, (bf16*)(ws + WS_WGU + (size_t)l * WGU_BYTES), 1 + up, scr, r, F.lane); continue; } r -= 4 * I_GU;
+        { const int l = r / I_D; r -= l * I_D; p0_transpose_item(a.in[14] + (size_t)l * DFF * DM, DFF, DM, (bf16*)(ws + WS_WD + (size_t)l * WD_BYTES), 0, scr, r, F.lane); }
     }
     const int gt = (F.vcu * NWAVES + F.wave) * 64 + F.lane, NGT = F.G * NWAVES * 64;
     for (int i = gt; i < NHEAD * CHUNK * CHUNK / 8; i += NGT) { const f32x4 x0 = ((const f32x4*)a.in[6])[2 * i], x1 = ((const f32x4*)a.in[6])[2 * i + 1];
         v4u o; o.x = pk2(x0.x, x0.y); o.y = pk2(x0.z, x0.w); o.z = pk2(x1.x, x1.y); o.w = pk2(x1.z, x1.w); ((v4u*)(ws + WS_WSB))[i] = o; }
-    for (int i = gt; i < NGRP * 1024 * 512 / 8; i += NGT) { const int g = i >> 16, r = (i >> 6) & 1023, c0 = (i & 63) * 8, k2 = r & 511, cs = r >> 9; float v[8];
-        const f32x4 g0 = *(const f32x4*)(a.in[9] + g * GD + c0), g1 = *(const f32x4*)(a.in[9] + g * GD + c0 + 4);
-#pragma unroll
-        for (int j = 0; j < 8; ++j) { const int idx = (k2 * (c0 + j)) & 511; float sn, cn; sincospif((float)idx * (2.0f / 512.0f), &sn, &cn); v[j] = (cs ? sn : cn) * (j < 4 ? g0[j & 3] : g1[j & 3]); }
+    for (int i = gt; i < 1024 * 512 / 8; i += NGT) { const int r = i >> 6, c0 = (i & 63) * 8, k2 = r & 511, cs = r >> 9; float v[8];
+#pragma unroll
+        for (int j = 0; j < 8; ++j) { const int idx = (k2 * (c0 + j)) & 511; float sn, cn; sincospif((float)idx * (2.0f / 512.0f), &sn, &cn); v[j] = cs ? sn : cn; }
         v4u o; o.x = pk2(v[0], v[1]); o.y = pk2(v[2], v[3]); o.z = pk2(v[4], v[5]); o.w = pk2(v[6], v[7]); ((v4u*)(ws + WS_D512))[i] = o; }
 #pragma unroll
     for (int which = 0; which < 2; ++which) {
-        const int S = which ? S_S : S_P, lg = which ? 12 : 11; bf16* AD = (bf16*)(ws + (which ? WS_ADS : WS_ADP)); const float inv = 2.0f / (float)S;
-        for (int i = gt; i < S * S / 8; i += NGT) { const int k1 = i >> (lg - 3), s0 = (i & ((S >> 3) - 1)) * 8; float cv[8], sv[8];
-#pragma unroll
-            for (int j = 0; j < 8; ++j) { const int idx = (k1 * (s0 + j)) & (S - 1); float sn, cn; sincospif((float)idx * inv, &sn, &cn); cv[j] = cn; sv[j] = -sn; }
-            v4u oc, os; oc.x = pk2(cv[0], cv[1]); oc.y = pk2(cv[2], cv[3]); oc.z = pk2(cv[4], cv[5]); oc.w = pk2(cv[6], cv[7]);
-            os.x = pk2(sv[0], sv[1]); os.y = pk2(sv[2], sv[3]); os.z = pk2(sv[4], sv[5]); os.w = pk2(sv[6], sv[7]);
-            *(v4u*)(AD + (size_t)k1 * 2 * S + s0) = oc; *(v4u*)(AD + (size_t)k1 * 2 * S + S + s0) = os; }
-    }
-    { bf16* XN = (bf16*)(ws + WS_XN); float* R0 = (float*)(ws + WS_CTL) + CW_R0;
-      for (int m = gw; m < MT; m += NGW) {
-        const float* xrow = (m < M_P) ? a.in[0] + (size_t)m * DM : a.in[1] + (size_t)(m - M_P) * DM;
-        const f32x4* xr = (const f32x4*)xrow + F.lane; v2u* o = (v2u*)(XN + (size_t)m * DM) + F.lane; float sq = 0.f;
-#pragma unroll
-        for (int j = 0; j < 16; ++j) { const f32x4 v = xr[64 * j]; sq += (v.x * v.x + v.y * v.y) + (v.z * v.z + v.w * v.w); v2u w; w.x = pk2(v.x, v.y); w.y = pk2(v.z, v.w); o[64 * j] = w; }
-        sq = wave_sum(sq);
-        if (F.lane == 0) R0[m] = 1.0f / sqrtf(sq * (1.0f / DM) + EPS); } }
+        const int S = which ? S_S : S_P, KP = S + 256, kp8 = KP / 8; bf16* AD = (bf16*)(ws + (which ? WS_ADS : WS_ADP)); const float inv = 2.0f / (float)S;
+        for (int i = gt; i < S * kp8; i += NGT) { const int k1 = i / kp8, k0 = (i - k1 * kp8) * 8; float v[8];
+#pragma unroll
+            for (int j = 0; j < 8; ++j) { const int k = k0 + j; int sidx; bool is_cos, zero = false;
+                if (k <= S / 2) { sidx = k; is_cos = true; } else if (k < S / 2 + 256) { sidx = 0; is_cos = true; zero = true; } else { sidx = k - (S / 2 + 256) + 1; is_cos = false; zero = sidx > S / 2 - 1; }
+                const int idx = (k1 * sidx) & (S - 1); float sn, cn; sincospif((float)idx * inv, &sn, &cn); v[j] = zero ? 0.0f : (is_cos ? cn : -sn); }
+            v4u o; o.x = pk2(v[0], v[1]); o.y = pk2(v[2], v[3]); o.z = pk2(v[4], v[5]); o.w = pk2(v[6], v[7]);
+            *(v4u*)(AD + (size_t)k1 * KP + k0) = o; }
+    }
+    rmsnorm_rows<false>(F, a.in[0], a.in[1], M_P, a.in[2], (bf16*)(ws + WS_XN), nullptr);
 }
 
 __device__ __forceinline__ void gate_phase(const Frame& F, const Args& a) {
-    const bf16* Z = (const bf16*)(a.ws + WS_BIG); bf16* Gout = (bf16*)(a.ws + WS_XN2); const bf16* WSB = (const bf16*)(a.ws + WS_WSB);
+    const bf16* Z = (const bf16*)(a.ws + WS_BIG); bf16* Gout = (bf16*)(a.ws + WS_XN); const bf16* WSB = (const bf16*)(a.ws + WS_WSB);
     const float* ln_g = a.in[4]; const float* ln_b = a.in[5]; const float* b_s = a.in[7];
     LAS float* st = (LAS float*)(F.lds + RING_OFF);
     LAS bf16* Vt = (LAS bf16*)(F.lds + RING_OFF + 4096);
@@ -482,6 +476,34 @@
             __syncthreads();
         }
     }
+}
+
+__device__ __forceinline__ void fold_norm_phase(const Frame& F, const float* x, const float* g, bf16* FOLD) {
+    const int gw = F.vcu * NWAVES + F.wave, NGW = F.G * NWAVES;
+    constexpr int IT_P = S_P / 2 + 1, IT_S = S_S / 2 + 1, NIT = NB_P * IT_P + NB_S * IT_S;
+    const f32x4* gr = (const f32x4*)g + F.lane;
+    for (int it = gw; it < NIT; it += NGW) {
+        int b, s, S, KP; size_t tok0, frow0;
+        if (it < NB_P * IT_P) { b = it / IT_P; s = it - b * IT_P; S = S_P; KP = KP_P; tok0 = (size_t)b * S_P; frow0 = (size_t)b * KP_P; }
+        else { const int r = it - NB_P * IT_P; b = r / IT_S; s = r - b * IT_S; S = S_S; KP = KP_S; tok0 = (size_t)M_P + (size_t)b * S_S; frow0 = (size_t)NB_P * KP_P + (size_t)b * KP_S; }
+        const bool single = (s == 0) || (s == S / 2);
+        const f32x4* xa = (const f32x4*)(x + (tok0 + s) * DM) + F.lane; const f32x4* xb = (const f32x4*)(x + (tok0 + (single ? s : S - s)) * DM) + F.lane;
+        f32x4 va[16], vb[16]; float sa = 0.f, sb = 0.f;
+#pragma unroll
+        for (int j = 0; j < 16; ++j) { va[j] = xa[64 * j]; vb[j] = xb[64 * j]; sa += (va[j].x * va[j].x + va[j].y * va[j].y) + (va[j].z * va[j].z + va[j].w * va[j].w); sb += (vb[j].x * vb[j].x + vb[j].y * vb[j].y) + (vb[j].z * vb[j].z + vb[j].w * vb[j].w); }
+        const float ra = 1.0f / sqrtf(wave_sum(sa) * (1.0f / DM) + EPS), rb = single ? 0.0f : 1.0f / sqrtf(wave_sum(sb) * (1.0f / DM) + EPS);
+        v2u* oe = (v2u*)(FOLD + (frow0 + s) * DM) + F.lane; v2u* oo = (v2u*)(FOLD + (frow0 + S / 2 + 256 + (s - 1)) * DM) + F.lane;
+#pragma unroll
+        for (int j = 0; j < 16; ++j) { const f32x4 gg = gr[64 * j]; const f32x4 ya = va[j] * ra * gg, yb = vb[j] * rb * gg; const f32x4 he = ya + yb, ho = ya - yb;
+            v2u w; w.x = pk2(he.x, he.y); w.y = pk2(he.z, he.w); oe[64 * j] = w;
+            if (!single) { v2u q; q.x = pk2(ho.x, ho.y); q.y = pk2(ho.z, ho.w); oo[64 * j] = q; } }
+    }
+    for (int it = gw; it < (NB_P + NB_S) * 256; it += NGW) { const int bb = it >> 8, k = it & 255; int S; size_t frow0;
+        if (bb < NB_P) { S = S_P; frow0 = (size_t)bb * KP_P; } else { S = S_S; frow0 = (size_t)NB_P * KP_P + (size_t)(bb - NB_P) * KP_S; }
+        const size_t row = frow0 + (k < 255 ? (size_t)(S / 2 + 1 + k) : (size_t)(S + 255));
+        v2u* o = (v2u*)(FOLD + row * DM) + F.lane; v2u z; z.x = 0u; z.y = 0u;
+#pragma unroll
+        for (int j = 0; j < 16; ++j) o[64 * j] = z; }
 }
 
 __global__ void __launch_bounds__(NWAVES * 64, 2) mega_fwd(Args args) {
@@ -502,42 +524,45 @@
 #define SEAM(k) do { if (IN(k) && IN((k) + 1)) xcd_barrier(bar); } while (0)
     LAS unsigned char* ring = F.lds + RING_OFF;
     const int bx = (int)blockIdx.x;
-    bf16* XN = (bf16*)(ws + WS_XN); bf16* XN2 = (bf16*)(ws + WS_XN2); bf16* BIG = (bf16*)(ws + WS_BIG);
+    bf16* XN = (bf16*)(ws + WS_XN); bf16* BIG = (bf16*)(ws + WS_BIG);
     const float* xp = args.in[0]; const float* xs = args.in[1];
-    float* R0 = (float*)(ws + WS_CTL) + CW_R0; float* SS = (float*)(ws + WS_CTL) + CW_SS;
-    typedef pg8::EpiRes<true> EpiResX; typedef pg8::EpiRes<false> EpiResL;
 
     if (IN(0)) { p0_prologue(F, args); } SEAM(0);
-    if (IN(1)) { pg8::Gemm g{XN, (const bf16*)(ws + WS_WIN), DM, DM, DM, 0, 0}; pg8::Order S; S.init(MT / 256, 2 * DM / 256, 1, F.G, bx);
-        pg8::EpiGelu<0> E{BIG, 2 * DM, R0}; pg8::gemm_phase<pg8::EpiGelu<0>>(ring, g, S, E); } SEAM(1);
+    if (IN(1)) { pg8::Gemm g{XN, (const bf16*)(ws + WS_WIN), DM, 64, DM, 0, 0, (size_t)256 * DM, (size_t)256 * DM, 128, 32768}; pg8::Order S; S.init(MT / 256, 2 * DM / 256, 1, F.G, bx);
+        pg8::EpiGelu E{BIG, 2 * DM}; pg8::gemm_phase<pg8::EpiGelu>(ring, g, S, E); } SEAM(1);
     if (IN(2)) { gate_phase(F, args); } SEAM(2);
-    if (IN(3)) { pg8::Gemm g{XN2, (const bf16*)(ws + WS_WOA), DM, DM, DM, 0, 0}; pg8::Order S; S.init(MT / 256, DM / 256, 1, F.G, bx);
-        EpiResX E{xp, xs, M_P / 256, args.out, DM, XN, SS}; pg8::gemm_phase<EpiResX>(ring, g, S, E); } SEAM(3);
-    if (IN(4)) { pg8::Gemm g{XN, (const bf16*)(ws + WS_WGU), DM, DM, DM, 0, 0}; pg8::Order S; S.init(MT / 256, 2 * DFF / 256, 1, F.G, bx);
-        pg8::EpiSwiglu<1> E{BIG, DFF, SS}; pg8::gemm_phase<pg8::EpiSwiglu<1>>(ring, g, S, E); } SEAM(4);
-    if (IN(5)) { pg8::Gemm g{BIG, (const bf16*)(ws + WS_WD), DFF, DFF, DFF, 0, 0}; pg8::Order S; S.init(MT / 256, DM / 256, 1, F.G, bx);
-        EpiResX E{args.out, args.out, 1 << 30, args.out, DM, XN, SS + MT}; pg8::gemm_phase<EpiResX>(ring, g, S, E); } SEAM(5);
-    if (IN(6)) { pg8::Gemm g{(const bf16*)(ws + WS_D512), XN, GD, DM, GD, (size_t)1024 * GD, (size_t)GD}; pg8::Order S; S.init(1024 / 256, MT / 256, NGRP, F.G, bx);
-        pg8::EpiFourA E{BIG, M_P, S_P, S_S, SS + MT}; pg8::gemm_phase<pg8::EpiFourA>(ring, g, S, E); } SEAM(6);
-    if (IN(7)) {
-        { pg8::Gemm g{(const bf16*)(ws + WS_ADP), BIG, 2 * S_P, 2 * S_P, 2 * S_P, 0, (size_t)S_P * 8192}; pg8::Order S; S.init(S_P / 256, DM / 256, NB_P, F.G, bx);
-          pg8::EpiScale E{XN2, DM, 0.0009765625f  , S_P}; pg8::gemm_phase<pg8::EpiScale>(ring, g, S, E); }
-        { pg8::Gemm g{(const bf16*)(ws + WS_ADS), BIG + (size_t)M_P * 8192, 2 * S_S, 2 * S_S, 2 * S_S, 0, (size_t)S_S * 8192}; pg8::Order S; S.init(S_S / 256, DM / 256, NB_S, F.G, bx);
-          pg8::EpiScale E{XN2 + (size_t)M_P * DM, DM, 0.00069053396600248784f  , S_S}; pg8::gemm_phase<pg8::EpiScale>(ring, g, S, E); }
-    } SEAM(7);
-    if (IN(8)) { pg8::Gemm g{XN2, (const bf16*)(ws + WS_WOB), DM, DM, DM, 0, 0}; pg8::Order S; S.init(MT / 256, DM / 256, 1, F.G, bx);
-        EpiResX E{args.out, args.out, 1 << 30, args.out, DM, XN, SS + 2 * MT}; pg8::gemm_phase<EpiResX>(ring, g, S, E); } SEAM(8);
-    if (IN(9)) { pg8::Gemm g{XN, (const bf16*)(ws + WS_WGU + WGU_BYTES), DM, DM, DM, 0, 0}; pg8::Order S; S.init(MT / 256, 2 * DFF / 256, 1, F.G, bx);
-        pg8::EpiSwiglu<1> E{BIG, DFF, SS + 2 * MT}; pg8::gemm_phase<pg8::EpiSwiglu<1>>(ring, g, S, E); } SEAM(9);
-    if (IN(10)) { pg8::Gemm g{BIG, (const bf16*)(ws + WS_WD + WD_BYTES), DFF, DFF, DFF, 0, 0}; pg8::Order S; S.init(MT / 256, DM / 256, 1, F.G, bx);
-        EpiResL E{args.out, args.out, 1 << 30, args.out, DM, nullptr, SS + 3 * MT}; pg8::gemm_phase<EpiResL>(ring, g, S, E); } SEAM(10);
-    if (IN(11)) {
-        const bool bad = (N_LAUNCHES == 1) && __hip_atomic_load((unsigned*)(ctl + CW_BAR) + XB_TMO, RLX_AGENT) != 0u;
-        const int gw = F.vcu * NWAVES + F.wave, NGW = F.G * NWAVES; const f32x4* gr = (const f32x4*)args.in[15] + F.lane;
-        for (int m = gw; m < MT; m += NGW) { f32x4* o = (f32x4*)(args.out + (size_t)m * DM) + F.lane;
-            float r = 1.0f / sqrtf(SS[3 * MT + m] * (1.0f / DM) + EPS); if (bad) r = __builtin_nanf("");
-#pragma unroll
-            for (int j = 0; j < 16; ++j) o[64 * j] = o[64 * j] * r * gr[64 * j]; }
+    if (IN(3)) { pg8::Gemm g{XN, (const bf16*)(ws + WS_WOA), DM, 64, DM, 0, 0, (size_t)256 * DM, (size_t)256 * DM, 128, 32768}; pg8::Order S; S.init(MT / 256, DM / 256, 1, F.G, bx);
+        pg8::EpiRes E{xp, xs, M_P / 256, args.out, DM}; pg8::gemm_phase<pg8::EpiRes>(ring, g, S, E); } SEAM(3);
+    if (IN(4)) { rmsnorm_rows<false>(F, args.out, args.out, MT, args.in[11], XN, nullptr); } SEAM(4);
+    if (IN(5)) { pg8::Gemm g{XN, (const bf16*)(ws + WS_WGU), DM, 64, DM, 0, 0, (size_t)256 * DM, (size_t)256 * DM, 128, 32768}; pg8::Order S; S.init(MT / 256, 2 * DFF / 256, 1, F.G, bx);
+        pg8::EpiSwiglu E{BIG, DFF}; pg8::gemm_phase<pg8::EpiSwiglu>(ring, g, S, E); } SEAM(5);
+    if (IN(6)) { pg8::Gemm g{BIG, (const bf16*)(ws + WS_WD), DFF, 64, DFF, 0, 0, (size_t)256 * DFF, (size_t)256 * DFF, 128, 32768}; pg8::Order S; S.init(MT / 256, DM / 256, 1, F.G, bx);
+        pg8::EpiRes E{args.out, args.out, 1 << 30, args.out, DM}; pg8::gemm_phase<pg8::EpiRes>(ring, g, S, E); } SEAM(6);
+    bf16* FOLD = BIG; bf16* TB = (bf16*)(ws + WS_BIG + BIG_T_OFF);
+    const pg8::FoldGeom fgeo{NB_P * FT_P, FT_P, FT_S, KP_P, KP_S, NB_P};
+    if (IN(7)) { fold_norm_phase(F, args.out, args.in[9], FOLD); } SEAM(7);
+    if (IN(8)) { pg8::Gemm g{(const bf16*)(ws + WS_D512), FOLD, GD, DM, GD, 0, (size_t)GD, (size_t)256 * GD, (size_t)256 * DM, 128, 128}; pg8::OrderFour S; S.init(NFT, NGRP, F.G, bx, fgeo);
+        pg8::EpiFourA E{TB, fgeo}; pg8::gemm_phase<pg8::EpiFourA, pg8::OrderFour>(ring, g, S, E); } SEAM(8);
+    if (IN(9)) {
+        { pg8::Gemm g{(const bf16*)(ws + WS_ADP), TB, KP_P, KP_P, KP_P, 0, (size_t)DM * KP_P, (size_t)256 * KP_P, (size_t)256 * KP_P, 128, 128}; pg8::Order S; S.init(S_P / 256, DM / 256, NB_P, F.G, bx);
+          pg8::EpiScale E{XN, DM, 0.0009765625f  , S_P}; pg8::gemm_phase<pg8::EpiScale>(ring, g, S, E); }
+        { pg8::Gemm g{(const bf16*)(ws + WS_ADS), TB + (size_t)NB_P * DM * KP_P, KP_S, KP_S, KP_S, 0, (size_t)DM * KP_S, (size_t)256 * KP_S, (size_t)256 * KP_S, 128, 128}; pg8::Order S; S.init(S_S / 256, DM / 256, NB_S, F.G, bx);
+          pg8::EpiScale E{XN + (size_t)M_P * DM, DM, 0.00069053396600248784f  , S_S}; pg8::gemm_phase<pg8::EpiScale>(ring, g, S, E); }
+    } SEAM(9);
+    if (IN(10)) { pg8::Gemm g{XN, (const bf16*)(ws + WS_WOB), DM, 64, DM, 0, 0, (size_t)256 * DM, (size_t)256 * DM, 128, 32768}; pg8::Order S; S.init(MT / 256, DM / 256, 1, F.G, bx);
+        pg8::EpiRes E{args.out, args.out, 1 << 30, args.out, DM}; pg8::gemm_phase<pg8::EpiRes>(ring, g, S, E); } SEAM(10);
+    if (IN(11)) { rmsnorm_rows<false>(F, args.out, args.out, MT, args.in[11] + DM, XN, nullptr); } SEAM(11);
+    if (IN(12)) { pg8::Gemm g{XN, (const bf16*)(ws + WS_WGU + WGU_BYTES), DM, 64, DM, 0, 0, (size_t)256 * DM, (size_t)256 * DM, 128, 32768}; pg8::Order S; S.init(MT / 256, 2 * DFF / 256, 1, F.G, bx);
+        pg8::EpiSwiglu E{BIG, DFF}; pg8::gemm_phase<pg8::EpiSwiglu>(ring, g, S, E); } SEAM(12);
+    if (IN(13)) { pg8::Gemm g{BIG, (const bf16*)(ws + WS_WD + WD_BYTES), DFF, 64, DFF, 0, 0, (size_t)256 * DFF, (size_t)256 * DFF, 128, 32768}; pg8::Order S; S.init(MT / 256, DM / 256, 1, F.G, bx);
+        pg8::EpiRes E{args.out, args.out, 1 << 30, args.out, DM}; pg8::gemm_phase<pg8::EpiRes>(ring, g, S, E); } SEAM(13);
+    if (IN(14)) {
+        rmsnorm_rows<true>(F, args.out, args.out, MT, args.in[15], nullptr, args.out);
+        if (N_LAUNCHES == 1 && __hip_atomic_load((unsigned*)(ctl + CW_BAR) + XB_TMO, RLX_AGENT) != 0u) {
+            const int gw = F.vcu * NWAVES + F.wave, NGW = F.G * NWAVES; const float q = __builtin_nanf("");
+            for (int m = gw; m < MT; m += NGW) { f32x4* o = (f32x4*)(args.out + (size_t)m * DM) + F.lane;
+#pragma unroll
+                for (int j = 0; j < 16; ++j) o[64 * j] = (f32x4){q, q, q, q}; } }
     }
 #undef IN
 #undef SEAM
```
